# Kernel tuning notes

Measured on AMD Instinct MI355X. Metric: run time of the kernel, lower is better.

Reference implementation:

```python
"""One inference step of a 2-layer YOCO-style hybrid decoder trunk serving a prompt group and a sample group with the same weights.

Layer pattern (DEPTH=2): layer 0 = S5 diagonal state-space mixer (mixer A); layer 1 = LongNet-style dilated sliding-window attention (mixer B) reading ONE shared K/V projected from the residual stream after the last A layer. Every layer also cross-attends (4 heads) into 256 memory tokens. Each layer: one combined input projection -> [mixer input | mixer SiLU gate | memory query | memory SiLU gate], one output projection over [gated mixer out | gated memory out], then DeepNorm post-LayerNorm x <- LN(alpha*x + out).

Inputs:
  x_prompt        (BATCH, SEQ, D_MODEL)
  x_sample        (DEC_BATCH, DEC_SEQ, D_MODEL)
  cache_mem_kv    (DEPTH, DEC_BATCH, N_MEM, 2, MEM_HEADS, HEAD_DIM)   per-layer memory keys/values
  state_ssm_re    (N_A_LAYERS, DEC_BATCH, SSM_GROUPS, SSM_STATE)      S5 state, real part
  state_ssm_im    (N_A_LAYERS, DEC_BATCH, SSM_GROUPS, SSM_STATE)      S5 state, imaginary part
  cache_dil1_kv   (DEC_BATCH, min(128, PAST_LEN), 2, HEADS_PER_GROUP, HEAD_DIM)   last rows of shared K/V, group (128,1)
  cache_dil4_kv   (DEC_BATCH, min(512, PAST_LEN), 2, HEADS_PER_GROUP, HEAD_DIM)   group (512,4)
  cache_dil16_kv  (DEC_BATCH, min(2048, PAST_LEN), 2, HEADS_PER_GROUP, HEAD_DIM)  group (2048,16)
  mem_prompt      (BATCH, N_MEM, D_MODEL)
  weights (see setup_inputs)
Returns the tuple:
  y_prompt        (BATCH, SEQ, D_MODEL)
  y_sample        (DEC_BATCH, DEC_SEQ, D_MODEL)
  mem_kv_prompt   (DEPTH, BATCH, N_MEM, 2, MEM_HEADS, HEAD_DIM)
  ssm_re_prompt, ssm_im_prompt   (N_A_LAYERS, BATCH, SSM_GROUPS, SSM_STATE)
  dil1_kv_prompt  (BATCH, min(128, SEQ), 2, HEADS_PER_GROUP, HEAD_DIM)
  dil4_kv_prompt  (BATCH, min(512, SEQ), 2, HEADS_PER_GROUP, HEAD_DIM)
  dil16_kv_prompt (BATCH, min(2048, SEQ), 2, HEADS_PER_GROUP, HEAD_DIM)
  ssm_re_sample, ssm_im_sample   (N_A_LAYERS, DEC_BATCH, SSM_GROUPS, SSM_STATE)
  dil1_kv_sample  (DEC_BATCH, min(128, PAST_LEN + DEC_SEQ), 2, HEADS_PER_GROUP, HEAD_DIM)
  dil4_kv_sample  (DEC_BATCH, min(512, PAST_LEN + DEC_SEQ), 2, HEADS_PER_GROUP, HEAD_DIM)
  dil16_kv_sample (DEC_BATCH, min(2048, PAST_LEN + DEC_SEQ), 2, HEADS_PER_GROUP, HEAD_DIM)
"""
import math
import jax, jax.numpy as jnp
from jax import lax

D_MODEL = 1024
BATCH = 8
SEQ = 2048
DEPTH = 2
DEC_BATCH = 128
DEC_SEQ = 4
PAST_LEN = 2048

N_A_LAYERS = DEPTH // 2
HEAD_DIM = 64
MIX_WIDTH = 3 * D_MODEL // 4
MEM_WIDTH = D_MODEL - MIX_WIDTH
MEM_HEADS = MEM_WIDTH // HEAD_DIM
N_MEM = 256
SSM_GROUP = 16
SSM_GROUPS = MIX_WIDTH // SSM_GROUP
SSM_STATE = 64
DIL_GROUPS = ((128, 1), (512, 4), (2048, 16))
N_DIL = len(DIL_GROUPS)
ATT_HEADS = MIX_WIDTH // HEAD_DIM
HEADS_PER_GROUP = ATT_HEADS // N_DIL
IN_SPLITS = (MIX_WIDTH, 2 * MIX_WIDTH, 2 * MIX_WIDTH + MEM_WIDTH)
IN_WIDTH = 2 * MIX_WIDTH + 2 * MEM_WIDTH
OUT_WIDTH = MIX_WIDTH + MEM_WIDTH
DEEPNORM_ALPHA = (2.0 * DEPTH) ** 0.25
DEEPNORM_BETA = (8.0 * DEPTH) ** -0.25
LN_EPS = 1e-5
SCALE = HEAD_DIM ** -0.5
NEG_INF = -1e30
DT_MIN, DT_MAX = 1e-3, 1e-1


def layer_norm(x, g, b):
    xf = x.astype(jnp.float32)
    mu = jnp.mean(xf, axis=-1, keepdims=True)
    var = jnp.mean(jnp.square(xf - mu), axis=-1, keepdims=True)
    return ((xf - mu) * lax.rsqrt(var + LN_EPS) * g + b).astype(x.dtype)


def alibi_slopes():
    return 2.0 ** (-8.0 * jnp.arange(1, ATT_HEADS + 1, dtype=jnp.float32) / ATT_HEADS)


def _linear_combine(left, right):
    a_l, b_l = left
    a_r, b_r = right
    return a_l * a_r, a_r * b_l + b_r


def s5_branch(u, h0_re, h0_im, lam_re, lam_im, log_dt, b_re, b_im, c_re, c_im, d_skip, w_glu, b_glu):
    """u: (B,T,MIX_WIDTH); h0: (B,G,P). Returns y (B,T,MIX_WIDTH) and final state (re, im)."""
    f32 = jnp.float32
    Bn, T, _ = u.shape
    lam = lax.complex(jnp.minimum(lam_re.astype(f32), -1e-4), lam_im.astype(f32))
    dt = jnp.exp(log_dt.astype(f32))[:, None]
    lam_bar = jnp.exp(lam * dt)
    b_bar = ((lam_bar - 1.0) / lam)[:, :, None] * lax.complex(b_re.astype(f32), b_im.astype(f32))
    c = lax.complex(c_re.astype(f32), c_im.astype(f32))
    h0 = lax.complex(h0_re.astype(f32), h0_im.astype(f32))
    ug = u.astype(f32).reshape(Bn, T, SSM_GROUPS, SSM_GROUP)
    bu = jnp.einsum('btgc,gpc->btgp', ug.astype(jnp.complex64), b_bar)
    bu = bu.at[:, 0].add(lam_bar * h0)
    a = jnp.broadcast_to(lam_bar, bu.shape)
    _, h = lax.associative_scan(_linear_combine, (a, bu), axis=1)
    y = jnp.real(jnp.einsum('btgp,gcp->btgc', h, c)) + d_skip.astype(f32) * ug
    y = jax.nn.gelu(y.reshape(Bn, T, MIX_WIDTH))
    y = y * jax.nn.sigmoid(y @ w_glu.astype(f32) + b_glu.astype(f32))
    h_last = h[:, -1]
    return y, (jnp.real(h_last), jnp.imag(h_last))


def mem_attention(q, mem_k, mem_v):
    """q: (B,T,MEM_WIDTH); mem_k/mem_v: (B,N_MEM,MEM_HEADS,HEAD_DIM)."""
    Bn, T, _ = q.shape
    q = q.reshape(Bn, T, MEM_HEADS, HEAD_DIM)
    s = jnp.einsum('bthe,bmhe->bhtm', q, mem_k).astype(jnp.float32) * SCALE
    p = jax.nn.softmax(s, axis=-1)
    o = jnp.einsum('bhtm,bmhe->bthe', p.astype(mem_v.dtype), mem_v)
    return o.reshape(Bn, T, MEM_WIDTH)


def _dilated_group_full(q, k, v, slopes, window, dil):
    """Causal dilated window attention over a full sequence. q,k,v: (B,S,H,E).
    Position t reads t - m*dil for m = 0..window/dil. Positions are split by residue mod dil;
    inside each residue stream the pattern is a band of window/dil+1 keys, evaluated in
    blocks of n queries against (previous block, current block)."""
    f32 = jnp.float32
    Bn, S, H, E = q.shape
    n = window // dil
    L = S // dil
    nblk = -(-L // n)
    Lp = nblk * n

    def strided(t, front):
        t = t.reshape(Bn, L, dil, H, E).transpose(0, 2, 1, 3, 4)
        return jnp.pad(t, ((0, 0), (0, 0), (front, Lp - L), (0, 0), (0, 0)))

    def banded(t):
        t = strided(t, n).reshape(Bn, dil, nblk + 1, n, H, E)
        return jnp.concatenate([t[:, :, :-1], t[:, :, 1:]], axis=3)

    qb = strided(q, 0).reshape(Bn, dil, nblk, n, H, E)
    kb, vb = banded(k), banded(v)
    i = jnp.arange(n)[:, None]
    u = jnp.arange(2 * n)[None, :]
    delta = i + n - u
    key_pos = (jnp.arange(nblk)[:, None, None] - 1) * n + u
    valid = (delta >= 0) & (delta <= n) & (key_pos >= 0)
    bias = -slopes.astype(f32)[:, None, None] * (delta * dil).astype(f32)
    s = jnp.einsum('brjihe,brjuhe->brjhiu', qb, kb).astype(f32) * SCALE + bias
    s = jnp.where(valid[:, None], s, NEG_INF)
    lse = jax.nn.logsumexp(s, axis=-1)
    p = jnp.exp(s - lse[..., None])
    o = jnp.einsum('brjhiu,brjuhe->brjihe', p.astype(vb.dtype), vb)
    o = o.reshape(Bn, dil, Lp, H, E)[:, :, :L].transpose(0, 2, 1, 3, 4).reshape(Bn, S, H, E)
    lse = lse.transpose(0, 1, 2, 4, 3).reshape(Bn, dil, Lp, H)[:, :, :L]
    lse = lse.transpose(0, 2, 1, 3).reshape(Bn, S, H)
    return o, lse


def _dilated_group_cached(q, k_new, v_new, buf_k, buf_v, slopes, window, dil):
    """Same attention for new tokens reading a window buffer. q,k_new,v_new: (B,T,H,E);
    buf_k/buf_v: (B,Lb,H,E) holding positions P-Lb..P-1."""
    f32 = jnp.float32
    T = q.shape[1]
    Lb = buf_k.shape[1]
    n = window // dil
    kc = jnp.concatenate([buf_k, k_new], axis=1)
    vc = jnp.concatenate([buf_v, v_new], axis=1)
    dist = jnp.arange(n + 1) * dil
    idx = Lb + jnp.arange(T)[:, None] - dist[None, :]
    valid = idx >= 0
    idx = jnp.maximum(idx, 0)
    kg = kc[:, idx]
    vg = vc[:, idx]
    bias = -slopes.astype(f32)[:, None, None] * dist.astype(f32)
    s = jnp.einsum('bthe,btmhe->bhtm', q, kg).astype(f32) * SCALE + bias
    s = jnp.where(valid, s, NEG_INF)
    lse = jax.nn.logsumexp(s, axis=-1)
    p = jnp.exp(s - lse[..., None])
    o = jnp.einsum('bhtm,btmhe->bthe', p.astype(vg.dtype), vg)
    return o, lse.transpose(0, 2, 1)


def _merge_groups(outs, lses):
    w = jax.nn.softmax(jnp.stack(lses, axis=0), axis=0)
    o = jnp.concatenate([outs[g].astype(jnp.float32) * w[g][..., None] for g in range(N_DIL)], axis=2)
    Bn, T = o.shape[0], o.shape[1]
    return o.reshape(Bn, T, MIX_WIDTH)


def dilated_attention_prompt(q, kv):
    slopes = alibi_slopes()
    outs, lses = [], []
    for g, (win, dil) in enumerate(DIL_GROUPS):
        hs = slice(g * HEADS_PER_GROUP, (g + 1) * HEADS_PER_GROUP)
        o, lse = _dilated_group_full(q[:, :, hs], kv[:, :, 0, hs], kv[:, :, 1, hs], slopes[hs], win, dil)
        outs.append(o)
        lses.append(lse)
    return _merge_groups(outs, lses)


def dilated_attention_sample(q, kv, buffers):
    slopes = alibi_slopes()
    outs, lses = [], []
    for g, (win, dil) in enumerate(DIL_GROUPS):
        hs = slice(g * HEADS_PER_GROUP, (g + 1) * HEADS_PER_GROUP)
        buf = buffers[g]
        o, lse = _dilated_group_cached(q[:, :, hs], kv[:, :, 0, hs], kv[:, :, 1, hs],
                                       buf[:, :, 0], buf[:, :, 1], slopes[hs], win, dil)
        outs.append(o)
        lses.append(lse)
    return _merge_groups(outs, lses)


def mixer_layer(x, mem_k, mem_v, branch, w_in, w_out, ln_g, ln_b):
    proj = x @ w_in
    u, gate, mq, mgate = jnp.split(proj, IN_SPLITS, axis=-1)
    y, aux = branch(u)
    y = y.astype(x.dtype) * jax.nn.silu(gate)
    m = mem_attention(mq, mem_k, mem_v).astype(x.dtype) * jax.nn.silu(mgate)
    out = jnp.concatenate([y, m], axis=-1) @ w_out
    return layer_norm(DEEPNORM_ALPHA * x + out, ln_g, ln_b), aux


def run_trunk(x, mem_kv, h0_re, h0_im, attn_fn, w_in, w_out, ln_g, ln_b, ssm_lambda_re, ssm_lambda_im,
              ssm_log_dt, ssm_b_re, ssm_b_im, ssm_c_re, ssm_c_im, ssm_d, w_glu, b_glu, w_kv_shared):
    h_re, h_im = [], []
    kv = None
    for l in range(DEPTH):
        mem_k, mem_v = mem_kv[l][:, :, 0], mem_kv[l][:, :, 1]
        if l < N_A_LAYERS:
            def branch(u, l=l):
                return s5_branch(u, h0_re[l], h0_im[l], ssm_lambda_re[l], ssm_lambda_im[l], ssm_log_dt[l],
                                 ssm_b_re[l], ssm_b_im[l], ssm_c_re[l], ssm_c_im[l], ssm_d[l], w_glu[l], b_glu[l])
            x, (hr, hi) = mixer_layer(x, mem_k, mem_v, branch, w_in[l], w_out[l], ln_g[l], ln_b[l])
            h_re.append(hr)
            h_im.append(hi)
            if l == N_A_LAYERS - 1:
                Bn, T, _ = x.shape
                kv = (x @ w_kv_shared).reshape(Bn, T, 2, ATT_HEADS, HEAD_DIM)
        else:
            def branch(u, kv=kv):
                Bn, T, _ = u.shape
                return attn_fn(u.reshape(Bn, T, ATT_HEADS, HEAD_DIM), kv), None
            x, _ = mixer_layer(x, mem_k, mem_v, branch, w_in[l], w_out[l], ln_g[l], ln_b[l])
    return x, jnp.stack(h_re, axis=0), jnp.stack(h_im, axis=0), kv


def setup_inputs(seed: int = 0) -> dict:
    key = jax.random.key(seed)
    ks = jax.random.split(key, 28)
    f32 = jnp.float32

    def nrm(k, shape, scale=1.0):
        return jax.random.normal(k, shape, f32) * scale

    win_lens = [min(w, PAST_LEN) for (w, _) in DIL_GROUPS]
    n_idx = jnp.arange(SSM_STATE, dtype=f32)
    return {
        "x_prompt": nrm(ks[0], (BATCH, SEQ, D_MODEL)),
        "x_sample": nrm(ks[1], (DEC_BATCH, DEC_SEQ, D_MODEL)),
        "cache_mem_kv": nrm(ks[2], (DEPTH, DEC_BATCH, N_MEM, 2, MEM_HEADS, HEAD_DIM)),
        "state_ssm_re": nrm(ks[3], (N_A_LAYERS, DEC_BATCH, SSM_GROUPS, SSM_STATE), 0.3),
        "state_ssm_im": nrm(ks[4], (N_A_LAYERS, DEC_BATCH, SSM_GROUPS, SSM_STATE), 0.3),
        "cache_dil1_kv": nrm(ks[5], (DEC_BATCH, win_lens[0], 2, HEADS_PER_GROUP, HEAD_DIM)),
        "cache_dil4_kv": nrm(ks[6], (DEC_BATCH, win_lens[1], 2, HEADS_PER_GROUP, HEAD_DIM)),
        "cache_dil16_kv": nrm(ks[7], (DEC_BATCH, win_lens[2], 2, HEADS_PER_GROUP, HEAD_DIM)),
        "mem_prompt": nrm(ks[8], (BATCH, N_MEM, D_MODEL)),
        "w_in": nrm(ks[9], (DEPTH, D_MODEL, IN_WIDTH), D_MODEL ** -0.5),
        "w_out": nrm(ks[10], (DEPTH, OUT_WIDTH, D_MODEL), OUT_WIDTH ** -0.5 * DEEPNORM_BETA),
        "ln_g": 1.0 + nrm(ks[11], (DEPTH, D_MODEL), 0.01),
        "ln_b": nrm(ks[12], (DEPTH, D_MODEL), 0.01),
        "w_mem_kv": jnp.concatenate([nrm(ks[13], (DEPTH, D_MODEL, MEM_WIDTH), D_MODEL ** -0.5),
                                     nrm(ks[14], (DEPTH, D_MODEL, MEM_WIDTH), D_MODEL ** -0.5 * DEEPNORM_BETA)], axis=-1),
        "ssm_lambda_re": -0.5 + nrm(ks[15], (N_A_LAYERS, SSM_GROUPS, SSM_STATE), 0.01),
        "ssm_lambda_im": math.pi * n_idx + nrm(ks[16], (N_A_LAYERS, SSM_GROUPS, SSM_STATE), 0.01),
        "ssm_log_dt": jax.random.uniform(ks[17], (N_A_LAYERS, SSM_GROUPS), f32, math.log(DT_MIN), math.log(DT_MAX)),
        "ssm_b_re": nrm(ks[18], (N_A_LAYERS, SSM_GROUPS, SSM_STATE, SSM_GROUP), (2 * SSM_GROUP) ** -0.5),
        "ssm_b_im": nrm(ks[19], (N_A_LAYERS, SSM_GROUPS, SSM_STATE, SSM_GROUP), (2 * SSM_GROUP) ** -0.5),
        "ssm_c_re": nrm(ks[20], (N_A_LAYERS, SSM_GROUPS, SSM_GROUP, SSM_STATE), 0.5),
        "ssm_c_im": nrm(ks[21], (N_A_LAYERS, SSM_GROUPS, SSM_GROUP, SSM_STATE), 0.5),
        "ssm_d": nrm(ks[22], (N_A_LAYERS, SSM_GROUPS, SSM_GROUP)),
        "w_glu": nrm(ks[23], (N_A_LAYERS, MIX_WIDTH, MIX_WIDTH), MIX_WIDTH ** -0.5),
        "b_glu": nrm(ks[24], (N_A_LAYERS, MIX_WIDTH), 0.01),
        "w_kv_shared": jnp.concatenate([nrm(ks[25], (D_MODEL, MIX_WIDTH), D_MODEL ** -0.5),
                                        nrm(ks[26], (D_MODEL, MIX_WIDTH), D_MODEL ** -0.5 * DEEPNORM_BETA)], axis=-1),
    }


def reference(x_prompt, x_sample, cache_mem_kv, state_ssm_re, state_ssm_im, cache_dil1_kv, cache_dil4_kv,
              cache_dil16_kv, mem_prompt, w_in, w_out, ln_g, ln_b, w_mem_kv, ssm_lambda_re, ssm_lambda_im,
              ssm_log_dt, ssm_b_re, ssm_b_im, ssm_c_re, ssm_c_im, ssm_d, w_glu, b_glu, w_kv_shared):
    weights = (w_in, w_out, ln_g, ln_b, ssm_lambda_re, ssm_lambda_im, ssm_log_dt, ssm_b_re, ssm_b_im,
               ssm_c_re, ssm_c_im, ssm_d, w_glu, b_glu, w_kv_shared)

    Bp = x_prompt.shape[0]
    mem_kv_prompt = jnp.einsum('bmd,ldk->lbmk', mem_prompt, w_mem_kv).reshape(
        DEPTH, Bp, N_MEM, 2, MEM_HEADS, HEAD_DIM)
    zeros = jnp.zeros((N_A_LAYERS, Bp, SSM_GROUPS, SSM_STATE), jnp.float32)
    y_prompt, ssm_re_prompt, ssm_im_prompt, kv_p = run_trunk(
        x_prompt, mem_kv_prompt, zeros, zeros, dilated_attention_prompt, *weights)
    S = kv_p.shape[1]
    win_p = [kv_p[:, S - min(win, S):, :, g * HEADS_PER_GROUP:(g + 1) * HEADS_PER_GROUP]
             for g, (win, _) in enumerate(DIL_GROUPS)]
    dil1_kv_prompt, dil4_kv_prompt, dil16_kv_prompt = win_p

    buffers = (cache_dil1_kv, cache_dil4_kv, cache_dil16_kv)

    def attn_sample(q, kv):
        return dilated_attention_sample(q, kv, buffers)

    y_sample, ssm_re_sample, ssm_im_sample, kv_s = run_trunk(
        x_sample, cache_mem_kv, state_ssm_re, state_ssm_im, attn_sample, *weights)
    win_s = []
    for g, (win, _) in enumerate(DIL_GROUPS):
        full = jnp.concatenate([buffers[g], kv_s[:, :, :, g * HEADS_PER_GROUP:(g + 1) * HEADS_PER_GROUP]], axis=1)
        keep = min(win, full.shape[1])
        win_s.append(full[:, full.shape[1] - keep:])
    dil1_kv_sample, dil4_kv_sample, dil16_kv_sample = win_s

    return (y_prompt, y_sample, mem_kv_prompt, ssm_re_prompt, ssm_im_prompt, dil1_kv_prompt, dil4_kv_prompt,
            dil16_kv_prompt, ssm_re_sample, ssm_im_sample, dil1_kv_sample, dil4_kv_sample, dil16_kv_sample)
```

## Files before the change

### kernel.hip

```cpp
#include <hip/hip_runtime.h>
#include <cstdio>
#include <cstdint>
#include <math.h>
namespace pg8 {
#define PG8_LAS __attribute__((address_space(3)))
typedef unsigned short bf16_t;
typedef short bf16x8 __attribute__((ext_vector_type(8)));
typedef float f32x4 __attribute__((ext_vector_type(4)));
typedef float f32x2 __attribute__((ext_vector_type(2)));
typedef unsigned u32x4 __attribute__((ext_vector_type(4)));
typedef unsigned u32x2 __attribute__((ext_vector_type(2)));
constexpr int BM = 256, BK = 64, HALF = 128, HTB = HALF * BK * 2, STAGE_BYTES = 8 * HTB, NXCD = 8, WGM = 8;

__host__ __device__ __forceinline__ int lds_byte(int r, int c) { const int st = (r >> 4) * 2 + (c >> 5), rr = r & 15, cc = c & 31, ob = rr * 64 + cc * 2; return st * 1024 + (ob ^ (((ob >> 9) & 1) << 5)); }
__host__ __device__ __forceinline__ void stage_rc(int b, int& R, int& C) { const int st = b / 1024, sb = b % 1024, swz = sb ^ (((sb >> 9) & 1) << 5); R = (st >> 1) * 16 + swz / 64; C = (st & 1) * 32 + (swz % 64) / 2; }
__host__ __device__ __forceinline__ int perm32(int rho) { const int n = rho >> 4, i = rho & 15; return 8 * (i >> 2) + 4 * n + (i & 3); }

struct Unit { int pm, pn, gb; };
struct Gemm { const bf16_t* A; const bf16_t* Bt; int lda, ldb, K; size_t bsA, bsB; };

struct StaticOrder {
    int nM, nN, nwg, G, c;
    __device__ __forceinline__ void init(int M, int N, int G_, int c_) { nM = M / BM; nN = N / BM; nwg = nM * nN; G = G_; c = c_; }
    __device__ __forceinline__ bool next(int i, Unit& u) const {
        const long L = (long)i * G + c; if (L >= nwg) return false;
        int wgid = (int)L; { const int q = nwg / NXCD, r = nwg % NXCD, xcd = wgid % NXCD, off = wgid / NXCD; wgid = (xcd < r ? xcd * (q + 1) : r * (q + 1) + (xcd - r) * q) + off; }
        const int nig = WGM * nN, gid = wgid / nig, fm = gid * WGM, gsz = (nM - fm) < WGM ? (nM - fm) : WGM;
        u.pm = fm + ((wgid % nig) % gsz); u.pn = (wgid % nig) / gsz; u.gb = 0; return true;
    }
};
struct BatchOrder {
    int nM, nwg, G, c;
    __device__ __forceinline__ void init(int nB, int nM_, int G_, int c_) { nM = nM_; nwg = nB * nM_; G = G_; c = c_; }
    __device__ __forceinline__ bool next(int i, Unit& u) const { const long L = (long)i * G + c; if (L >= nwg) return false; u.gb = (int)L / nM; u.pm = (int)L % nM; u.pn = 0; return true; }
};

__device__ __forceinline__ unsigned cvt_pk_bf16(float lo, float hi) { unsigned r; asm volatile("v_cvt_pk_bf16_f32 %0, %1, %2" : "=v"(r) : "v"(lo), "v"(hi)); return r; }
__device__ __forceinline__ float bf_lo(unsigned w) { return __uint_as_float(w << 16); }
__device__ __forceinline__ float bf_hi(unsigned w) { return __uint_as_float(w & 0xffff0000u); }

template <class Epi, class Sched, bool ALIGN_EPI>
__device__ __forceinline__ void gemm_phase(PG8_LAS unsigned char* lds, const Gemm g, const Sched& S, const Epi& E, const int wid  ) {
    int lane_ = (int)__builtin_amdgcn_mbcnt_hi(~0u, __builtin_amdgcn_mbcnt_lo(~0u, 0u)); asm volatile("" : "+v"(lane_));
    const int lane = lane_, tid = wid * 64 + lane, wr = wid >> 2, wc = wid & 3, fr = lane & 15, fq = lane >> 4;
    const int K = g.K, nt = K / BK;
    unsigned voffA[2], voffB[2];
#pragma unroll
    for (int i = 0; i < 2; ++i) { int R, C; stage_rc(tid * 16 + i * 8192, R, C); const int Rb = Epi::PERM ? ((R & ~31) + perm32(R & 31)) : R;
        voffA[i] = (unsigned)(R * g.lda + C) * 2u; voffB[i] = (unsigned)(Rb * g.ldb + C) * 2u; }
    const size_t kstep = (size_t)(BK * 2);
    const size_t hstepA = (size_t)HALF * g.lda * 2, hstepB = (size_t)HALF * g.ldb * 2;
    const size_t tstepA = 2 * hstepA, tstepB = 2 * hstepB;
    const unsigned ldsw = (unsigned)wid * 1024u;
    const int aoff = lds_byte(wr * 64 + fr, fq * 8), boff = lds_byte(wc * 32 + fr, fq * 8);
#define PG8_SA(b, h) (((b) * 2 + (h)) * HTB)
#define PG8_SB(b, h) ((4 + (b) * 2 + (h)) * HTB)
#define PG8_STAGE(bufoff, gbase, voff) do { _Pragma("unroll") for (int _i = 0; _i < 2; ++_i) \
        __builtin_amdgcn_global_load_lds((const unsigned*)((const char*)(gbase) + (voff)[_i]), (PG8_LAS unsigned*)(lds + (bufoff) + ldsw + _i * 8192), 16, 0, 0); } while (0)
#define PG8_LDA(dst, b, h) do { _Pragma("unroll") for (int m = 0; m < 4; ++m) _Pragma("unroll") for (int k = 0; k < 2; ++k) dst[m][k] = *(const PG8_LAS bf16x8*)(lds + PG8_SA(b, h) + aoff + m * 2048 + k * 1024); } while (0)
#define PG8_LDB(dst, b, h) do { _Pragma("unroll") for (int n = 0; n < 2; ++n) _Pragma("unroll") for (int k = 0; k < 2; ++k) dst[n][k] = *(const PG8_LAS bf16x8*)(lds + PG8_SB(b, h) + boff + n * 2048 + k * 1024); } while (0)
#define PG8_MMA(ai, bj, At, Bt) do { __builtin_amdgcn_s_setprio(1); _Pragma("unroll") for (int m = 0; m < 4; ++m) _Pragma("unroll") for (int n = 0; n < 2; ++n) _Pragma("unroll") for (int k = 0; k < 2; ++k) \
        acc[ai][bj][m][n] = __builtin_amdgcn_mfma_f32_16x16x32_bf16(Bt[n][k], At[m][k], acc[ai][bj][m][n], 0, 0, 0); __builtin_amdgcn_s_setprio(0); } while (0)
#define PG8_WAIT_V(n) asm volatile("s_waitcnt vmcnt(" #n ")" ::: "memory")
#define PG8_WAIT_L(n) asm volatile("s_waitcnt lgkmcnt(" #n ")" ::: "memory")
#define PG8_BAR __builtin_amdgcn_s_barrier()
#define PG8_SCHED __builtin_amdgcn_sched_barrier(0)
#define PG8_APTR(u) ((const char*)g.A + ((size_t)(u).gb * g.bsA) * 2 + (size_t)(u).pm * tstepA)
#define PG8_BPTR(u) ((const char*)g.Bt + ((size_t)(u).gb * g.bsB) * 2 + (size_t)(u).pn * tstepB)
    Unit cur, nxt; int ui = 0;
    if (!S.next(0, cur)) return;
    f32x4 acc[2][2][4][2];
#pragma unroll
    for (int a = 0; a < 2; ++a)
#pragma unroll
        for (int b = 0; b < 2; ++b)
#pragma unroll
            for (int m = 0; m < 4; ++m)
#pragma unroll
                for (int n = 0; n < 2; ++n) acc[a][b][m][n] = (f32x4){0.f, 0.f, 0.f, 0.f};
    bf16x8 At[4][2], B0[2][2], B1[2][2];
    const char* cA = PG8_APTR(cur); const char* cB = PG8_BPTR(cur);
    PG8_STAGE(PG8_SB(0, 0), cB, voffB); PG8_STAGE(PG8_SB(0, 1), cB + hstepB, voffB); PG8_STAGE(PG8_SA(0, 0), cA, voffA); PG8_STAGE(PG8_SA(0, 1), cA + hstepA, voffA);
    if (wr == 1) PG8_BAR;
    PG8_WAIT_V(2); PG8_BAR;
    PG8_STAGE(PG8_SB(1, 0), cB + kstep, voffB); PG8_STAGE(PG8_SA(1, 0), cA + kstep, voffA); PG8_STAGE(PG8_SB(1, 1), cB + hstepB + kstep, voffB);
    PG8_WAIT_V(6); PG8_BAR;
    for (;;) {
        const bool has_next = S.next(ui + 1, nxt);
        const char* nA = has_next ? PG8_APTR(nxt) : cA; const char* nB = has_next ? PG8_BPTR(nxt) : cB;
        for (int t = 0; t < nt; t += 2) {
            const bool last = (t == nt - 2);
            const char* a1 = cA + (size_t)(t + 1) * kstep;
            const char* a2 = last ? nA : cA + (size_t)(t + 2) * kstep; const char* b2 = last ? nB : cB + (size_t)(t + 2) * kstep;
            const char* a3 = a2 + kstep; const char* b3 = b2 + kstep;
            PG8_LDB(B0, 0, 0); PG8_LDB(B1, 0, 1); PG8_SCHED; PG8_LDA(At, 0, 0); PG8_STAGE(PG8_SA(1, 1), a1 + hstepA, voffA);
            PG8_WAIT_V(8); PG8_WAIT_L(0); PG8_BAR; PG8_MMA(0, 0, At, B0); PG8_MMA(0, 1, At, B1); PG8_BAR; PG8_SCHED;
            PG8_LDA(At, 0, 1); PG8_STAGE(PG8_SB(0, 0), b2, voffB); PG8_STAGE(PG8_SB(0, 1), b2 + hstepB, voffB); PG8_STAGE(PG8_SA(0, 0), a2, voffA);
            PG8_WAIT_V(8); PG8_WAIT_L(0); PG8_BAR; PG8_MMA(1, 0, At, B0); PG8_MMA(1, 1, At, B1); PG8_BAR; PG8_SCHED;
            PG8_LDB(B0, 1, 0); PG8_LDB(B1, 1, 1); PG8_SCHED; PG8_LDA(At, 1, 0); PG8_STAGE(PG8_SA(0, 1), a2 + hstepA, voffA);
            PG8_WAIT_V(8); PG8_WAIT_L(0); PG8_BAR; PG8_MMA(0, 0, At, B0); PG8_MMA(0, 1, At, B1); PG8_BAR; PG8_SCHED;
            PG8_LDA(At, 1, 1); PG8_STAGE(PG8_SB(1, 0), b3, voffB); PG8_STAGE(PG8_SB(1, 1), b3 + hstepB, voffB); PG8_STAGE(PG8_SA(1, 0), a3, voffA);
            PG8_WAIT_V(8); PG8_WAIT_L(0); PG8_BAR; PG8_MMA(1, 0, At, B0); PG8_MMA(1, 1, At, B1); PG8_BAR; PG8_SCHED;
        }
        if constexpr (ALIGN_EPI) { if (wr == 0) PG8_BAR; }
        E(acc, cur, wr, wc, fr, fq);
        if (!has_next) break;
#pragma unroll
        for (int a = 0; a < 2; ++a)
#pragma unroll
            for (int b = 0; b < 2; ++b)
#pragma unroll
                for (int m = 0; m < 4; ++m)
#pragma unroll
                    for (int n = 0; n < 2; ++n) acc[a][b][m][n] = (f32x4){0.f, 0.f, 0.f, 0.f};
        cur = nxt; cA = nA; cB = nB; ++ui;
        if constexpr (ALIGN_EPI) { if (wr == 1) PG8_BAR; }
    }
    PG8_WAIT_V(0);
    if constexpr (!ALIGN_EPI) { if (wr == 0) PG8_BAR; }
    PG8_BAR;
#undef PG8_SA
#undef PG8_SB
#undef PG8_STAGE
#undef PG8_LDA
#undef PG8_LDB
#undef PG8_MMA
#undef PG8_WAIT_V
#undef PG8_WAIT_L
#undef PG8_BAR
#undef PG8_SCHED
#undef PG8_APTR
#undef PG8_BPTR
}
}
constexpr int NWAVES = 8;
constexpr int DM = 1024, BP = 8, SEQ = 2048, BS = 128, TS = 4;
constexpr int MP = BP * SEQ, MS = BS * TS, MT = MP + MS;
constexpr int INW = 2048, MIX = 768, NMEM = 256, NG = 48, NP = 64, NC = 16, NH = 12;
constexpr int PRW = 1280;
constexpr int KVW = 3584;
constexpr int UGK = 384;
constexpr float ALPHA = 1.41421356237309515f, LN_EPS = 1e-5f;
constexpr size_t O_Y = 0, O_MEMKV = 17301504, O_SRE_P = 19398656, O_SIM_P = 19423232, O_D1P = 19447808, O_D4P = 19972096,
                 O_D16P = 22069248, O_SRE_S = 30457856, O_SIM_S = 30851072, O_D1S = 31244288, O_D4S = 39632896, O_D16S = 73187328;
constexpr size_t MiB = 1u << 20;
constexpr size_t WS_CTL = 0, CTL_ZERO_BYTES = 1 * MiB;
constexpr size_t WS_WIN0 = 1 * MiB;
constexpr size_t WS_WB1 = 5 * MiB;
constexpr size_t WS_WOUT0 = 12 * MiB;
constexpr size_t WS_WOUT1 = 14 * MiB;
constexpr size_t WS_WGLU = 16 * MiB;
constexpr size_t WS_WMEM = 18 * MiB;
constexpr size_t WS_MEMB = 20 * MiB;
constexpr size_t WS_PT = 24 * MiB;
constexpr size_t WS_TQ = 30 * MiB;
constexpr size_t WS_TAB = 39 * MiB;
constexpr size_t WS_MKVB = 40 * MiB;
constexpr size_t WS_XB = 44 * MiB;
constexpr size_t WS_UGH = 78 * MiB;
constexpr size_t WS_US = 114 * MiB;
constexpr size_t WS_PROJR = 115 * MiB;
constexpr size_t WS_SST = 157 * MiB;
constexpr size_t WS_Y = 181 * MiB;
constexpr size_t WS_A1 = 206 * MiB;
constexpr size_t WS_R = 240 * MiB;
constexpr size_t WS_X1 = 307 * MiB;
constexpr size_t WS_X1B = 374 * MiB;
constexpr size_t WS_KVP = 408 * MiB;
constexpr size_t WS_ATT = 524 * MiB;
constexpr size_t WS_LSE = 549 * MiB;
constexpr size_t WS_END = 551 * MiB;
constexpr int TB_L16R = 0, TB_L16I = 3072, TB_LBR = 6144, TB_LBI = 9216, TB_BBR = 12288, TB_BBI = 12288 + 49152;
constexpr int CW_BAR = 4096;

constexpr int RING_OFF = 0, RING_BYTES = 131072;
constexpr int LDSCTL_OFF = RING_BYTES, MISC_OFF = LDSCTL_OFF + 320;
constexpr int LDS_BYTES = 147456;

#define GAS __attribute__((address_space(1)))
#define LAS __attribute__((address_space(3)))
typedef unsigned short bf16;
typedef unsigned v4u __attribute__((ext_vector_type(4)));
typedef unsigned v2u __attribute__((ext_vector_type(2)));
typedef float f32x4 __attribute__((ext_vector_type(4)));
typedef short bf16x8 __attribute__((ext_vector_type(8)));
typedef GAS unsigned gu32;
#define RLX_AGENT __ATOMIC_RELAXED, __HIP_MEMORY_SCOPE_AGENT
#define LDS_WAIT() asm volatile("s_waitcnt lgkmcnt(0)" ::: "memory")
#define VM_WAIT() asm volatile("s_waitcnt vmcnt(0)" ::: "memory")
__device__ __forceinline__ unsigned f2bf(float f) { unsigned u = __builtin_bit_cast(unsigned, f); return (u + 0x7fffu + ((u >> 16) & 1u)) >> 16; }
__device__ __forceinline__ unsigned pk2(float lo, float hi) { return f2bf(lo) | (f2bf(hi) << 16); }
__device__ __forceinline__ float bf2f(unsigned short h) { return __uint_as_float((unsigned)h << 16); }

__device__ __forceinline__ int lane_id() { int l = (int)__builtin_amdgcn_mbcnt_hi(~0u, __builtin_amdgcn_mbcnt_lo(~0u, 0u)); asm volatile("" : "+v"(l)); return l; }
#define XB_TMO      128
#define XB_XCNT(j)  (256  + 64 * (j))
#define XB_XSUB(j)  (1280 + 64 * (j))
#define XB_XGEN(j)  (2304 + 64 * (j))
#define XB_TOP      3328
#define XB_TOPGEN   3392
#define XCD_BAR_WORDS 3456
#define XB_SPIN_CAP (1u << 18)
__device__ __forceinline__ unsigned xb_ld(unsigned* p)              { return __hip_atomic_load(p, __ATOMIC_RELAXED, __HIP_MEMORY_SCOPE_AGENT); }
__device__ __forceinline__ unsigned xb_add(unsigned* p, unsigned v) { return __hip_atomic_fetch_add(p, v, __ATOMIC_RELAXED, __HIP_MEMORY_SCOPE_AGENT); }
__device__ __forceinline__ unsigned xb_xcc_id() { return (unsigned)__builtin_amdgcn_s_getreg((3 << 11) | 20) & 0xFu; }
#define XB_SPIN(cond, bar) do { unsigned _sp = 0; while (cond) { __builtin_amdgcn_s_sleep(1); \
    if ((++_sp & 255u) == 0u) { if (xb_ld(&(bar)[XB_TMO])) break; if (_sp > XB_SPIN_CAP) { atomicAdd(&(bar)[XB_TMO], 1u); break; } } } } while (0)
struct XcdBarrier { unsigned* bar; unsigned x; volatile LAS unsigned* st; };
__device__ __forceinline__ XcdBarrier xcd_barrier_post(unsigned* bar, volatile LAS unsigned* st, int wave) {
    XcdBarrier b; b.bar = bar; b.x = xb_xcc_id(); b.st = st;
    if (wave == 0 && lane_id() == 0) (void)xb_add(&bar[XB_XCNT(b.x)], 1u);
    return b;
}
__device__ __forceinline__ void xcd_barrier_complete(unsigned* bar, unsigned x, unsigned& nloc, unsigned& nx) {
    const unsigned G = gridDim.x * gridDim.y * gridDim.z;
    unsigned sum, cnt, mine, sp = 0u;
    for (;;) {
        sum = 0u; cnt = 0u; mine = 0u;
#pragma unroll
        for (unsigned j = 0; j < 16; ++j) { const unsigned c = xb_ld(&bar[XB_XCNT(j)]); sum += c; cnt += (c > 0u) ? 1u : 0u; mine = (j == x) ? c : mine; }
        if (sum == G) break;
        __builtin_amdgcn_s_sleep(1);
        if ((++sp & 255u) == 0u) { if (xb_ld(&bar[XB_TMO])) break; if (sp > XB_SPIN_CAP) { atomicAdd(&bar[XB_TMO], 1u); break; } }
    }
    nloc = mine > 0u ? mine : 1u; nx = cnt > 0u ? cnt : 1u;
}
__device__ __forceinline__ void xcd_barrier(const XcdBarrier& b, int wave) {
    asm volatile("s_waitcnt vmcnt(0)" ::: "memory");
    __syncthreads();
    if (wave == 0 && lane_id() == 0) {
        unsigned* bar = b.bar;
        __builtin_amdgcn_s_waitcnt(0);
        unsigned nloc = b.st[0], nx = b.st[1];
        if (nloc == 0u) { xcd_barrier_complete(bar, b.x, nloc, nx); b.st[0] = nloc; b.st[1] = nx; }
        const unsigned old = xb_add(&bar[XB_XSUB(b.x)], 1u);
        const unsigned gen = old / nloc;
        if (old + 1u == (gen + 1u) * nloc) {
            __builtin_amdgcn_fence(__ATOMIC_RELEASE, "agent");
            asm volatile("s_waitcnt vmcnt(0)" ::: "memory");
            const unsigned og = xb_add(&bar[XB_TOP], 1u);
            const unsigned tg = og / nx;
            if (og + 1u == (tg + 1u) * nx) xb_add(&bar[XB_TOPGEN], 1u);
            else XB_SPIN(xb_ld(&bar[XB_TOPGEN]) == tg, bar);
            __builtin_amdgcn_fence(__ATOMIC_ACQUIRE, "agent");
            xb_add(&bar[XB_XGEN(b.x)], 1u);
            asm volatile("s_waitcnt vmcnt(0)" ::: "memory");
        } else {
            XB_SPIN(xb_ld(&bar[XB_XGEN(b.x)]) == gen, bar);
            __builtin_amdgcn_fence(__ATOMIC_ACQUIRE, "agent");
            asm volatile("s_waitcnt vmcnt(0)" ::: "memory");
        }
    }
    __syncthreads();
}

struct Frame {
    LAS unsigned char* lds;
    volatile LAS unsigned* MISC;
    gu32* ctl;
    int wave;
    int vcu, G;
    unsigned char* ws;
    float* out;
};
__device__ __forceinline__ float wave_sum(float v) {
#pragma unroll
    for (int o = 1; o < 64; o <<= 1) v += __shfl_xor(v, o);
    return v;
}
__device__ __forceinline__ float wave_max(float v) {
#pragma unroll
    for (int o = 1; o < 64; o <<= 1) v = fmaxf(v, __shfl_xor(v, o));
    return v;
}
__device__ __forceinline__ int opaque_i(int x) { asm volatile("" : "+v"(x)); return x; }
#define TID_OF(F) ((F).wave * 64 + lane_id())
__device__ __forceinline__ void p0_transpose_item(const float* W, int K, int N, bf16* WT, int row_off, LAS float* scr, int item, int lane) {
    const int nblk = N / 32, kb = item / nblk, nb = item % nblk, k0 = 64 * kb, n0 = 32 * nb;
#pragma unroll 8
    for (int i = 0; i < 32; ++i) { const int kk = 2 * i + (lane >> 5); scr[kk * 33 + (lane & 31)] = W[(size_t)(k0 + kk) * N + n0 + (lane & 31)]; }
    LDS_WAIT(); asm volatile("" ::: "memory");
    const int c = lane & 7;
#pragma unroll
    for (int j = 0; j < 4; ++j) { const int n = (lane >> 3) + 8 * j; const LAS float* s = scr + (8 * c) * 33 + n;
        v4u o; o.x = pk2(s[0 * 33], s[1 * 33]); o.y = pk2(s[2 * 33], s[3 * 33]); o.z = pk2(s[4 * 33], s[5 * 33]); o.w = pk2(s[6 * 33], s[7 * 33]);
        *(GAS v4u*)(WT + (size_t)(row_off + n0 + n) * K + k0 + 8 * c) = o; }
    LDS_WAIT(); asm volatile("" ::: "memory");
}
__device__ __forceinline__ void row_to_bf16(const float* xrow, bf16* orow, int lane) {
    const GAS f32x4* xr = (const GAS f32x4*)xrow + lane;
    GAS unsigned long long* o8 = (GAS unsigned long long*)orow + lane;
#pragma unroll
    for (int j = 0; j < 4; ++j) { const f32x4 v = xr[64 * j]; o8[64 * j] = (unsigned long long)pk2(v.x, v.y) | ((unsigned long long)pk2(v.z, v.w) << 32); }
}
__device__ __forceinline__ void s5_tables_group(int g, const float* lam_re, const float* lam_im, const float* log_dt, const float* b_re, const float* b_im,
                                                const float* c_re, const float* c_im, const float* dsk, bf16* PT, bf16* TQ, float* TAB, LAS float* L, int tid) {
    LAS float* pwr = L;
    LAS float* pwi = L + 1088;
    LAS float* cre = L + 2176;
    LAS float* cim = L + 3200;
    LAS float* bbr = L + 4224;
    LAS float* bbi = L + 5248;
    LAS float* dk = L + 6272;
    LAS float* Kd = L + 6288;
    {
        const int p = tid & 63, dd = tid >> 6, gp = g * 64 + p;
        const double lr = fmin((double)lam_re[gp], -1e-4), li = (double)lam_im[gp], dt = exp((double)log_dt[g]);
        for (int d = dd; d <= 16; d += 8) {
            const double mag = exp((double)d * lr * dt), ang = (double)d * li * dt;
            pwr[d * 64 + p] = (float)(mag * cos(ang)); pwi[d * 64 + p] = (float)(mag * sin(ang));
            if (d == 16) { TAB[TB_L16R + gp] = (float)(mag * cos(ang)); TAB[TB_L16I + gp] = (float)(mag * sin(ang)); }
            if (d == 1) { TAB[TB_LBR + gp] = (float)(mag * cos(ang)); TAB[TB_LBI + gp] = (float)(mag * sin(ang)); }
        }
        if (dd == 0) {
            const double mag = exp(lr * dt), ang = li * dt, zr = mag * cos(ang), zi = mag * sin(ang);
            const double a = zr - 1.0, b = zi, den = lr * lr + li * li;
            const double cr = (a * lr + b * li) / den, ci = (b * lr - a * li) / den;
            for (int c = 0; c < 16; ++c) {
                const double br = b_re[gp * 16 + c], bi = b_im[gp * 16 + c];
                const float vr = (float)(cr * br - ci * bi), vi = (float)(cr * bi + ci * br);
                bbr[p * 16 + c] = vr; bbi[p * 16 + c] = vi;
                TAB[TB_BBR + gp * 16 + c] = vr; TAB[TB_BBI + gp * 16 + c] = vi;
            }
        }
        for (int i = tid; i < 1024; i += 512) { cre[i] = c_re[g * 1024 + i]; cim[i] = c_im[g * 1024 + i]; }
        if (tid < 16) dk[tid] = dsk[g * 16 + tid];
    }
    __syncthreads();
    for (int r = 0; r < 8; ++r) {
        const int idx = tid + 512 * r, d = idx >> 8, c = (idx >> 4) & 15, c2 = idx & 15;
        float s = 0.f;
        for (int p = 0; p < 64; ++p) {
            const float zr = cre[c * 64 + p] * pwr[d * 64 + p] - cim[c * 64 + p] * pwi[d * 64 + p];
            const float zi = cre[c * 64 + p] * pwi[d * 64 + p] + cim[c * 64 + p] * pwr[d * 64 + p];
            s += zr * bbr[p * 16 + c2] - zi * bbi[p * 16 + c2];
        }
        Kd[idx] = s;
    }
    __syncthreads();
    bf16* tq = TQ + (size_t)g * 256 * 384;
    for (int q = tid; q < 256 * 48; q += 512) {
        const int row = q / 48, kc = (q % 48) * 8, j = row >> 4, c = row & 15;
        float v[8];
        if (kc < 256) {
            const int i = kc >> 4, c0 = kc & 15;
#pragma unroll
            for (int e = 0; e < 8; ++e) { float x = 0.f; if (i <= j) { x = Kd[((j - i) << 8) + (c << 4) + c0 + e]; if (i == j && c == c0 + e) x += dk[c]; } v[e] = x; }
        } else {
            const int n0 = kc - 256;
#pragma unroll
            for (int e = 0; e < 8; ++e) { const int n = n0 + e, p = n & 63;
                const float zr = cre[c * 64 + p] * pwr[(j + 1) * 64 + p] - cim[c * 64 + p] * pwi[(j + 1) * 64 + p];
                const float zi = cre[c * 64 + p] * pwi[(j + 1) * 64 + p] + cim[c * 64 + p] * pwr[(j + 1) * 64 + p];
                v[e] = n < 64 ? zr : -zi; }
        }
        v4u o; o.x = pk2(v[0], v[1]); o.y = pk2(v[2], v[3]); o.z = pk2(v[4], v[5]); o.w = pk2(v[6], v[7]);
        *(GAS v4u*)(tq + (size_t)row * 384 + kc) = o;
    }
    bf16* pt = PT + (size_t)g * 256 * 256;
    for (int q = tid; q < 256 * 32; q += 512) {
        const int n = q >> 5, kc = (q & 31) * 8, i = kc >> 4, c0 = kc & 15, p = n & 63;
        float v[8];
#pragma unroll
        for (int e = 0; e < 8; ++e) {
            float x = 0.f;
            if (n < 128) { const float ar = pwr[(15 - i) * 64 + p], ai = pwi[(15 - i) * 64 + p], br = bbr[p * 16 + c0 + e], bi = bbi[p * 16 + c0 + e];
                x = n < 64 ? (ar * br - ai * bi) : (ar * bi + ai * br); }
            v[e] = x;
        }
        v4u o; o.x = pk2(v[0], v[1]); o.y = pk2(v[2], v[3]); o.z = pk2(v[4], v[5]); o.w = pk2(v[6], v[7]);
        *(GAS v4u*)(pt + (size_t)n * 256 + kc) = o;
    }
    __syncthreads();
}
template <int UNR>
__device__ __forceinline__ void copy_cache(const float* buf, float* out, int win, int wg, int nwg, int tid) {
    const long per_b = (long)(win - 4) * 128;
    const long ppb = per_b / 512;
    const long total = ppb * BS;
    for (long p0 = (long)wg * UNR; p0 < total; p0 += (long)nwg * UNR) {
        f32x4 v[UNR];
#pragma unroll
        for (int u = 0; u < UNR; ++u) { const long p = p0 + u; if (p < total) { const long b = p / ppb, r = (p % ppb) * 512 + tid;
            v[u] = __builtin_nontemporal_load((const f32x4*)buf + b * (long)win * 128 + 512 + r); } }
#pragma unroll
        for (int u = 0; u < UNR; ++u) { const long p = p0 + u; if (p < total) { const long b = p / ppb, r = (p % ppb) * 512 + tid;
            __builtin_nontemporal_store(v[u], (f32x4*)out + b * (long)win * 128 + r); } }
    }
}
__device__ __forceinline__ void p0_prologue(Frame& F, const float* const* in) {
    const int gw = F.vcu * NWAVES + F.wave, NGW = F.G * NWAVES;
    const int lane = lane_id();
    if (F.vcu < NG)
        s5_tables_group(F.vcu, in[14], in[15], in[16], in[17], in[18], in[19], in[20], in[21], (bf16*)(F.ws + WS_PT), (bf16*)(F.ws + WS_TQ), (float*)(F.ws + WS_TAB),
                        (LAS float*)(F.lds + RING_OFF), TID_OF(F));
    LAS float* scr = (LAS float*)(F.lds + RING_OFF + F.wave * 16384);
    constexpr int I0 = 16 * 64, I1 = 16 * 48, I2 = 16 * 64, I3 = 16 * 32, I4 = 16 * 32, I5 = 12 * 24, I6 = 16 * 16, I7 = 16 * 16;
    constexpr int NITEMS = I0 + I1 + I2 + I3 + I4 + I5 + I6 + I7;
    const float* w_in = in[9]; const float* w_out = in[10]; const float* w_mem = in[13]; const float* w_glu = in[22]; const float* w_kv = in[24];
    for (int it = gw; it < NITEMS; it += NGW) {
        int r = it;
        if (r < I0) { p0_transpose_item(w_in, 1024, 2048, (bf16*)(F.ws + WS_WIN0), 0, scr, r, lane); continue; } r -= I0;
        if (r < I1) { p0_transpose_item(w_kv, 1024, 1536, (bf16*)(F.ws + WS_WB1), 0, scr, r, lane); continue; } r -= I1;
        if (r < I2) { p0_transpose_item(w_in + (size_t)1024 * 2048, 1024, 2048, (bf16*)(F.ws + WS_WB1), 1536, scr, r, lane); continue; } r -= I2;
        if (r < I3) { p0_transpose_item(w_out, 1024, 1024, (bf16*)(F.ws + WS_WOUT0), 0, scr, r, lane); continue; } r -= I3;
        if (r < I4) { p0_transpose_item(w_out + (size_t)1024 * 1024, 1024, 1024, (bf16*)(F.ws + WS_WOUT1), 0, scr, r, lane); continue; } r -= I4;
        if (r < I5) { p0_transpose_item(w_glu, 768, 768, (bf16*)(F.ws + WS_WGLU), 0, scr, r, lane); continue; } r -= I5;
        if (r < I6) { p0_transpose_item(w_mem, 1024, 512, (bf16*)(F.ws + WS_WMEM), 0, scr, r, lane); continue; } r -= I6;
        p0_transpose_item(w_mem + (size_t)1024 * 512, 1024, 512, (bf16*)(F.ws + WS_WMEM), 512, scr, r, lane);
    }
    for (int m = gw; m < MT + BP * NMEM; m += NGW) {
        if (m < MP) row_to_bf16(in[0] + (size_t)m * DM, (bf16*)(F.ws + WS_XB) + (size_t)m * DM, lane);
        else if (m < MT) row_to_bf16(in[1] + (size_t)(m - MP) * DM, (bf16*)(F.ws + WS_XB) + (size_t)m * DM, lane);
        else row_to_bf16(in[8] + (size_t)(m - MT) * DM, (bf16*)(F.ws + WS_MEMB) + (size_t)(m - MT) * DM, lane);
    }
}

struct EpiProj0 {
    static constexpr bool PERM = true;
    bf16* UGH; bf16* US; bf16* PROJR;
    __device__ __forceinline__ void operator()(const pg8::f32x4 (&acc)[2][2][4][2], const pg8::Unit& u, int wr, int wc, int fr, int fq) const {
        const int row0 = u.pm * 256 + wr * 64 + fr, col0 = u.pn * 256 + wc * 32 + 8 * fq;
#pragma unroll
        for (int ai = 0; ai < 2; ++ai)
#pragma unroll
            for (int m = 0; m < 4; ++m) {
                const int row = row0 + ai * 128 + m * 16;
#pragma unroll
                for (int bj = 0; bj < 2; ++bj) {
                    const int col = col0 + bj * 128;
                    const pg8::f32x4 v0 = acc[ai][bj][m][0], v1 = acc[ai][bj][m][1];
                    pg8::u32x4 w; w.x = pg8::cvt_pk_bf16(v0[0], v0[1]); w.y = pg8::cvt_pk_bf16(v0[2], v0[3]); w.z = pg8::cvt_pk_bf16(v1[0], v1[1]); w.w = pg8::cvt_pk_bf16(v1[2], v1[3]);
                    bf16* dst;
                    if (u.pn < 3) {
                        if (u.pm < 64) { const int b = row >> 11, t = row & 2047, g = col >> 4;
                            dst = UGH + ((size_t)(g * 1024 + b * 128 + (t >> 4)) * UGK + (t & 15) * 16 + (col & 15)); }
                        else dst = US + (size_t)(row - MP) * MIX + col;
                    } else dst = PROJR + (size_t)row * PRW + (col - MIX);
                    *(pg8::u32x4*)dst = w;
                }
            }
    }
};
struct EpiMemKV {
    static constexpr bool PERM = false;
    float* out; bf16* MKVB;
    __device__ __forceinline__ void operator()(const pg8::f32x4 (&acc)[2][2][4][2], const pg8::Unit& u, int wr, int wc, int fr, int fq) const {
        const int row0 = u.pm * 256 + wr * 64 + fr, col0 = u.pn * 256 + wc * 32 + 4 * fq;
#pragma unroll
        for (int ai = 0; ai < 2; ++ai)
#pragma unroll
            for (int m = 0; m < 4; ++m) {
                const int row = row0 + ai * 128 + m * 16;
#pragma unroll
                for (int bj = 0; bj < 2; ++bj)
#pragma unroll
                    for (int n = 0; n < 2; ++n) {
                        const int col = col0 + bj * 128 + n * 16, l = col >> 9, k = col & 511;
                        const size_t idx = ((size_t)l * 2048 + row) * 512 + k;
                        const pg8::f32x4 v = acc[ai][bj][m][n];
                        *(pg8::f32x4*)(out + O_MEMKV + idx) = v;
                        pg8::u32x2 w; w.x = pg8::cvt_pk_bf16(v[0], v[1]); w.y = pg8::cvt_pk_bf16(v[2], v[3]);
                        *(pg8::u32x2*)(MKVB + idx) = w;
                    }
            }
    }
};
__device__ __forceinline__ float fast_sigmoid(float x) { return __builtin_amdgcn_rcpf(1.f + __builtin_amdgcn_exp2f(-1.4426950408889634f * x)); }
__device__ __forceinline__ float fast_silu(float x) { return x * fast_sigmoid(x); }
__device__ __forceinline__ float fast_gelu_tanh(float x) { const float z = 0.7978845608028654f * (x + 0.044715f * x * x * x); return x * fast_sigmoid(2.f * z); }
struct EpiS {
    static constexpr bool PERM = false;
    float* SST;
    __device__ __forceinline__ void operator()(const pg8::f32x4 (&acc)[2][2][4][2], const pg8::Unit& u, int wr, int wc, int fr, int fq) const {
        const int row0 = u.pm * 256 + wr * 64 + fr, col0 = wc * 32 + 4 * fq;
#pragma unroll
        for (int ai = 0; ai < 2; ++ai)
#pragma unroll
            for (int m = 0; m < 4; ++m) {
                const int row = row0 + ai * 128 + m * 16;
#pragma unroll
                for (int n = 0; n < 2; ++n) *(pg8::f32x4*)(SST + ((size_t)(u.gb * 1024 + row) * 128 + col0 + n * 16)) = acc[ai][0][m][n];
            }
    }
};
__device__ __forceinline__ void s5_carry_scan(const pg8::Unit& u, const float* __restrict__ SST, bf16* __restrict__ UGH, const float* __restrict__ TAB, float* __restrict__ out, int tid) {
    if (tid < 128) {
        const int bl = tid >> 6, p = tid & 63, g = u.gb, b = 2 * u.pm + bl;
        const float lr = TAB[TB_L16R + g * 64 + p], li = TAB[TB_L16I + g * 64 + p];
        float hr = 0.f, hi = 0.f;
        const float* s = SST + (size_t)(g * 1024 + b * 128) * 128 + p;
        bf16* h = UGH + (size_t)(g * 1024 + b * 128) * UGK + 256 + p;
        float cr[16], ci[16], nr_[16], ni_[16];
#pragma unroll
        for (int j = 0; j < 16; ++j) { cr[j] = s[(size_t)j * 128]; ci[j] = s[(size_t)j * 128 + 64]; }
#pragma unroll 1
        for (int k0 = 0; k0 < 128; k0 += 16) {
            if (k0 + 16 < 128) {
#pragma unroll
                for (int j = 0; j < 16; ++j) { nr_[j] = s[(size_t)(k0 + 16 + j) * 128]; ni_[j] = s[(size_t)(k0 + 16 + j) * 128 + 64]; }
            }
#pragma unroll
            for (int j = 0; j < 16; ++j) {
                h[(size_t)(k0 + j) * UGK] = (bf16)f2bf(hr); h[(size_t)(k0 + j) * UGK + 64] = (bf16)f2bf(hi);
                const float nr = lr * hr - li * hi + cr[j], ni = lr * hi + li * hr + ci[j];
                hr = nr; hi = ni;
            }
#pragma unroll
            for (int j = 0; j < 16; ++j) { cr[j] = nr_[j]; ci[j] = ni_[j]; }
        }
        out[O_SRE_P + (size_t)(b * 48 + g) * 64 + p] = hr; out[O_SIM_P + (size_t)(b * 48 + g) * 64 + p] = hi;
    }
}
struct EpiY {
    static constexpr bool PERM = true;
    bf16* Y;
    __device__ __forceinline__ void operator()(const pg8::f32x4 (&acc)[2][2][4][2], const pg8::Unit& u, int wr, int wc, int fr, int fq) const {
        const int row0 = u.pm * 256 + wr * 64 + fr, col0 = wc * 32 + 8 * fq;
#pragma unroll
        for (int ai = 0; ai < 2; ++ai)
#pragma unroll
            for (int m = 0; m < 4; ++m) {
                const int R = row0 + ai * 128 + m * 16, b = R >> 7, k = R & 127;
#pragma unroll
                for (int bj = 0; bj < 2; ++bj) {
                    const int col = col0 + bj * 128, j = col >> 4, c0 = col & 15;
                    const pg8::f32x4 v0 = acc[ai][bj][m][0], v1 = acc[ai][bj][m][1];
                    pg8::u32x4 w;
                    w.x = pg8::cvt_pk_bf16(fast_gelu_tanh(v0[0]), fast_gelu_tanh(v0[1])); w.y = pg8::cvt_pk_bf16(fast_gelu_tanh(v0[2]), fast_gelu_tanh(v0[3]));
                    w.z = pg8::cvt_pk_bf16(fast_gelu_tanh(v1[0]), fast_gelu_tanh(v1[1])); w.w = pg8::cvt_pk_bf16(fast_gelu_tanh(v1[2]), fast_gelu_tanh(v1[3]));
                    *(pg8::u32x4*)(Y + ((size_t)(b * 2048 + k * 16 + j) * MIX + u.gb * 16 + c0)) = w;
                }
            }
    }
};
__device__ __forceinline__ void s5_sample_task(int b, int g, const float* const* in, const float* TAB, const bf16* US, bf16* Y, float* out, int lane) {
    const int gp = g * 64 + lane;
    const float lr = TAB[TB_LBR + gp], li = TAB[TB_LBI + gp];
    float br[16], bi[16], cr[16], ci[16];
#pragma unroll
    for (int q = 0; q < 4; ++q) { const f32x4 a = *(const f32x4*)(TAB + TB_BBR + gp * 16 + 4 * q), c = *(const f32x4*)(TAB + TB_BBI + gp * 16 + 4 * q);
        br[4 * q] = a.x; br[4 * q + 1] = a.y; br[4 * q + 2] = a.z; br[4 * q + 3] = a.w; bi[4 * q] = c.x; bi[4 * q + 1] = c.y; bi[4 * q + 2] = c.z; bi[4 * q + 3] = c.w; }
#pragma unroll
    for (int c = 0; c < 16; ++c) { cr[c] = in[19][(size_t)(g * 16 + c) * 64 + lane]; ci[c] = in[20][(size_t)(g * 16 + c) * 64 + lane]; }
    float hr = in[3][(size_t)(b * 48 + g) * 64 + lane], hi = in[4][(size_t)(b * 48 + g) * 64 + lane];
    float v[64];
#pragma unroll
    for (int t = 0; t < 4; ++t) {
        const bf16* up = US + (size_t)(b * 4 + t) * MIX + g * 16;
        const v4u u0 = *(const v4u*)up, u1 = *(const v4u*)(up + 8);
        float uu[16];
        uu[0] = pg8::bf_lo(u0.x); uu[1] = pg8::bf_hi(u0.x); uu[2] = pg8::bf_lo(u0.y); uu[3] = pg8::bf_hi(u0.y); uu[4] = pg8::bf_lo(u0.z); uu[5] = pg8::bf_hi(u0.z); uu[6] = pg8::bf_lo(u0.w); uu[7] = pg8::bf_hi(u0.w);
        uu[8] = pg8::bf_lo(u1.x); uu[9] = pg8::bf_hi(u1.x); uu[10] = pg8::bf_lo(u1.y); uu[11] = pg8::bf_hi(u1.y); uu[12] = pg8::bf_lo(u1.z); uu[13] = pg8::bf_hi(u1.z); uu[14] = pg8::bf_lo(u1.w); uu[15] = pg8::bf_hi(u1.w);
        float bur = 0.f, bui = 0.f;
#pragma unroll
        for (int c = 0; c < 16; ++c) { bur += br[c] * uu[c]; bui += bi[c] * uu[c]; }
        const float nr = lr * hr - li * hi + bur, ni = lr * hi + li * hr + bui;
        hr = nr; hi = ni;
#pragma unroll
        for (int c = 0; c < 16; ++c) v[t * 16 + c] = cr[c] * hr - ci[c] * hi;
    }
    out[O_SRE_S + (size_t)(b * 48 + g) * 64 + lane] = hr; out[O_SIM_S + (size_t)(b * 48 + g) * 64 + lane] = hi;
#define TR_STEP(N, MSK, SH) { const bool bit = (lane >> SH) & 1; _Pragma("unroll") for (int i = 0; i < N / 2; ++i) { const float send = bit ? v[i] : v[i + N / 2]; const float keep = bit ? v[i + N / 2] : v[i]; v[i] = keep + __shfl_xor(send, MSK); } }
    TR_STEP(64, 32, 5) TR_STEP(32, 16, 4) TR_STEP(16, 8, 3) TR_STEP(8, 4, 2) TR_STEP(4, 2, 1) TR_STEP(2, 1, 0)
#undef TR_STEP
    const int t = lane >> 4, c = lane & 15;
    const float uv = bf2f(US[(size_t)(b * 4 + t) * MIX + g * 16 + c]);
    const float y = v[0] + in[21][g * 16 + c] * uv;
    Y[(size_t)(MP + b * 4 + t) * MIX + g * 16 + c] = (bf16)f2bf(fast_gelu_tanh(y));
}
struct EpiGlu {
    static constexpr bool PERM = true;
    const bf16* Y; const bf16* PROJR; const float* b_glu; bf16* A1;
    __device__ __forceinline__ void operator()(const pg8::f32x4 (&acc)[2][2][4][2], const pg8::Unit& u, int wr, int wc, int fr, int fq) const {
        const int row0 = u.pm * 256 + wr * 64 + fr, col0 = u.pn * 256 + wc * 32 + 8 * fq;
#pragma unroll
        for (int bj = 0; bj < 2; ++bj) {
            const int col = col0 + bj * 128;
            const pg8::f32x4 b0 = *(const pg8::f32x4*)(b_glu + col), b1 = *(const pg8::f32x4*)(b_glu + col + 4);
#pragma unroll
            for (int ai = 0; ai < 2; ++ai)
#pragma unroll
                for (int m = 0; m < 4; ++m) {
                    const int row = row0 + ai * 128 + m * 16;
                    const pg8::u32x4 yv = *(const pg8::u32x4*)(Y + (size_t)row * MIX + col);
                    const pg8::u32x4 gv = *(const pg8::u32x4*)(PROJR + (size_t)row * PRW + col);
                    const pg8::f32x4 z0 = acc[ai][bj][m][0] + b0, z1 = acc[ai][bj][m][1] + b1;
                    float o[8];
                    o[0] = pg8::bf_lo(yv.x) * fast_sigmoid(z0[0]) * fast_silu(pg8::bf_lo(gv.x)); o[1] = pg8::bf_hi(yv.x) * fast_sigmoid(z0[1]) * fast_silu(pg8::bf_hi(gv.x));
                    o[2] = pg8::bf_lo(yv.y) * fast_sigmoid(z0[2]) * fast_silu(pg8::bf_lo(gv.y)); o[3] = pg8::bf_hi(yv.y) * fast_sigmoid(z0[3]) * fast_silu(pg8::bf_hi(gv.y));
                    o[4] = pg8::bf_lo(yv.z) * fast_sigmoid(z1[0]) * fast_silu(pg8::bf_lo(gv.z)); o[5] = pg8::bf_hi(yv.z) * fast_sigmoid(z1[1]) * fast_silu(pg8::bf_hi(gv.z));
                    o[6] = pg8::bf_lo(yv.w) * fast_sigmoid(z1[2]) * fast_silu(pg8::bf_lo(gv.w)); o[7] = pg8::bf_hi(yv.w) * fast_sigmoid(z1[3]) * fast_silu(pg8::bf_hi(gv.w));
                    pg8::u32x4 w; w.x = pg8::cvt_pk_bf16(o[0], o[1]); w.y = pg8::cvt_pk_bf16(o[2], o[3]); w.z = pg8::cvt_pk_bf16(o[4], o[5]); w.w = pg8::cvt_pk_bf16(o[6], o[7]);
                    *(pg8::u32x4*)(A1 + (size_t)row * DM + col) = w;
                }
        }
    }
};

typedef float f32x16 __attribute__((ext_vector_type(16)));
typedef short v4i16_t __attribute__((ext_vector_type(4)));
__device__ __forceinline__ void pv_tile(f32x16 (&o)[2], const f32x16& p, const LAS unsigned char* vl, int lane) {
    const int hh = lane >> 5, gq = lane >> 4, q = (lane & 15) >> 2, pp = lane & 3;
    const LAS unsigned char* base = vl + (4 * hh + q) * 128 + (16 * (gq & 1) + 4 * pp) * 2;
#pragma unroll
    for (int s = 0; s < 2; ++s) {
        pg8::u32x4 pw; pw.x = pg8::cvt_pk_bf16(p[8 * s + 0], p[8 * s + 1]); pw.y = pg8::cvt_pk_bf16(p[8 * s + 2], p[8 * s + 3]);
        pw.z = pg8::cvt_pk_bf16(p[8 * s + 4], p[8 * s + 5]); pw.w = pg8::cvt_pk_bf16(p[8 * s + 6], p[8 * s + 7]);
        const bf16x8 pa = __builtin_bit_cast(bf16x8, pw);
#pragma unroll
        for (int db = 0; db < 2; ++db) {
            const v4i16_t lo = __builtin_amdgcn_ds_read_tr16_b64_v4i16((LAS v4i16_t*)(base + (16 * s) * 128 + db * 64));
            const v4i16_t hi = __builtin_amdgcn_ds_read_tr16_b64_v4i16((LAS v4i16_t*)(base + (16 * s + 8) * 128 + db * 64));
            const bf16x8 vf = (bf16x8){lo[0], lo[1], lo[2], lo[3], hi[0], hi[1], hi[2], hi[3]};
            o[db] = __builtin_amdgcn_mfma_f32_32x32x16_bf16(pa, vf, o[db], 0, 0, 0);
        }
    }
}
__device__ __forceinline__ float half_max(float v) { return fmaxf(v, __shfl_xor(v, 32)); }
__device__ __forceinline__ float half_sum(float v) { return v + __shfl_xor(v, 32); }
__device__ __forceinline__ void load_kfrag(bf16x8 (&kf)[4], const bf16* krow, int hh) {
#pragma unroll
    for (int ks = 0; ks < 4; ++ks) kf[ks] = *(const bf16x8*)(krow + 16 * ks + 8 * hh);
}
__device__ __forceinline__ f32x16 qk_mma(const bf16x8 (&kf)[4], const bf16x8 (&qf)[4]) {
    f32x16 acc = {};
#pragma unroll
    for (int ks = 0; ks < 4; ++ks) acc = __builtin_amdgcn_mfma_f32_32x32x16_bf16(kf[ks], qf[ks], acc, 0, 0, 0);
    return acc;
}
template <class VRow> __device__ __forceinline__ void load_v_tile(v4u (&tmp)[4], const VRow& vrow, int lane) {
#pragma unroll
    for (int i = 0; i < 4; ++i) { const int piece = lane + 64 * i, key = piece >> 3, ch = piece & 7; tmp[i] = *(const v4u*)(vrow(key) + ch * 8); }
}
__device__ __forceinline__ void write_v_tile(LAS unsigned char* vl, const v4u (&tmp)[4], int lane) {
#pragma unroll
    for (int i = 0; i < 4; ++i) *(LAS v4u*)(vl + (lane + 64 * i) * 16) = tmp[i];
}
__device__ __forceinline__ float red16(float d) { d += __shfl_xor(d, 1); d += __shfl_xor(d, 2); d += __shfl_xor(d, 4); d += __shfl_xor(d, 8); return d; }
__device__ __forceinline__ float max16(float d) { d = fmaxf(d, __shfl_xor(d, 1)); d = fmaxf(d, __shfl_xor(d, 2)); d = fmaxf(d, __shfl_xor(d, 4)); d = fmaxf(d, __shfl_xor(d, 8)); return d; }
__device__ __forceinline__ f32x4 bf4_to_f4(v2u w) { return (f32x4){pg8::bf_lo(w.x), pg8::bf_hi(w.x), pg8::bf_lo(w.y), pg8::bf_hi(w.y)}; }
constexpr int SCP = 264;

__device__ __forceinline__ void mem_attn_prompt_task(int b, int h, int qblk, const bf16* qbase, const bf16* gbase, int qpitch, const bf16* mkv  ,
                                                     bf16* A1, LAS unsigned char* vl, int lane_in) {
    const int lane = lane_id(); (void)lane_in;
    const int qi = lane & 31, hh = lane >> 5;
    const size_t qrow = (size_t)b * SEQ + qblk * 32 + qi;
    bf16x8 qf[4];
#pragma unroll
    for (int ks = 0; ks < 4; ++ks) qf[ks] = *(const bf16x8*)(qbase + qrow * qpitch + h * 64 + 16 * ks + 8 * hh);
    const bf16* kb = mkv + (size_t)qi * 512 + h * 64;
    float mx = -1e30f;
    {
        bf16x8 kf[4], kn[4];
        load_kfrag(kf, kb, hh);
#pragma unroll 1
        for (int kt = 0; kt < 8; ++kt) {
            if (kt + 1 < 8) load_kfrag(kn, kb + (size_t)(kt + 1) * 32 * 512, hh);
            const f32x16 st = qk_mma(kf, qf);
#pragma unroll
            for (int r = 0; r < 16; ++r) mx = fmaxf(mx, st[r]);
#pragma unroll
            for (int ks = 0; ks < 4; ++ks) kf[ks] = kn[ks];
        }
    }
    mx = half_max(mx);
    const float c2 = 0.125f * 1.4426950408889634f;
    float l = 0.f;
    f32x16 o[2] = {};
    {
        bf16x8 kf[4], kn[4]; v4u vt[4], vn[4];
        load_kfrag(kf, kb, hh);
        load_v_tile(vt, [&](int key) { return mkv + (size_t)key * 512 + 256 + h * 64; }, lane);
#pragma unroll 1
        for (int kt = 0; kt < 8; ++kt) {
            if (kt + 1 < 8) { load_kfrag(kn, kb + (size_t)(kt + 1) * 32 * 512, hh);
                              load_v_tile(vn, [&](int key) { return mkv + (size_t)((kt + 1) * 32 + key) * 512 + 256 + h * 64; }, lane); }
            f32x16 st = qk_mma(kf, qf);
#pragma unroll
            for (int r = 0; r < 16; ++r) { const float e = __builtin_amdgcn_exp2f((st[r] - mx) * c2); st[r] = e; l += e; }
            write_v_tile(vl, vt, lane);
            LDS_WAIT();
            pv_tile(o, st, vl, lane);
            LDS_WAIT();
#pragma unroll
            for (int ks = 0; ks < 4; ++ks) { kf[ks] = kn[ks]; vt[ks] = vn[ks]; }
        }
    }
    l = half_sum(l);
    const float il = 1.f / l;
#pragma unroll
    for (int r = 0; r < 16; ++r) {
        const int q = (r & 3) + 8 * (r >> 2) + 4 * hh;
        const float ilq = __shfl(il, q);
        const size_t row = (size_t)b * SEQ + qblk * 32 + q;
#pragma unroll
        for (int db = 0; db < 2; ++db) {
            const int d = db * 32 + qi;
            const float gate = bf2f(gbase[row * qpitch + h * 64 + d]);
            A1[row * DM + MIX + h * 64 + d] = (bf16)f2bf(o[db][r] * ilq * fast_silu(gate));
        }
    }
}
__device__ __forceinline__ void mem_attn_sample_wg(int srow, const bf16* qbase, const bf16* gbase, int qpitch, const float* cache_l  ,
                                                   bf16* A1, LAS float* scs, LAS f32x4* red, int wave) {
    const int lane = lane_id();
    const size_t row = (size_t)MP + srow;
    const float* kvu = cache_l + (size_t)(srow / TS) * NMEM * 512 + (size_t)wave * 512;
    const int l4 = lane * 4, li = lane & 15;
    LAS float* sch = scs + (lane >> 4) * SCP;
    const float c2 = 0.125f * 1.4426950408889634f;
    f32x4 q4 = bf4_to_f4(*(const v2u*)(qbase + row * qpitch + l4)); q4 = q4 * c2;
    {
        f32x4 kk[32];
#pragma unroll
        for (int i = 0; i < 32; ++i) kk[i] = *(const f32x4*)(kvu + (size_t)i * 8 * 512 + l4);
#pragma unroll
        for (int i = 0; i < 32; ++i) { const float d = red16(q4.x * kk[i].x + q4.y * kk[i].y + q4.z * kk[i].z + q4.w * kk[i].w); if (li == (i & 15)) sch[wave + 8 * i] = d; }
    }
    LDS_WAIT(); __syncthreads();
    float mx = -1e30f;
#pragma unroll
    for (int i = 0; i < NMEM / 16; ++i) mx = fmaxf(mx, sch[li + 16 * i]);
    mx = max16(mx);
    float sum = 0.f;
#pragma unroll
    for (int i = 0; i < NMEM / 16; ++i) sum += __builtin_amdgcn_exp2f(sch[li + 16 * i] - mx);
    sum = red16(sum);
    f32x4 o4 = {0.f, 0.f, 0.f, 0.f};
    {
        f32x4 vv[32];
#pragma unroll
        for (int i = 0; i < 32; ++i) vv[i] = *(const f32x4*)(kvu + (size_t)i * 8 * 512 + 256 + l4);
#pragma unroll
        for (int i = 0; i < 32; ++i) o4 = o4 + vv[i] * __builtin_amdgcn_exp2f(sch[wave + 8 * i] - mx);
    }
    red[wave * 64 + lane] = o4;
    LDS_WAIT(); __syncthreads();
    if (wave == 0) {
        f32x4 o = red[lane];
#pragma unroll
        for (int w = 1; w < 8; ++w) o = o + red[w * 64 + lane];
        const float inv = 1.f / sum;
        const f32x4 g4 = bf4_to_f4(*(const v2u*)(gbase + row * qpitch + l4));
        v2u w2; w2.x = pk2(o.x * inv * fast_silu(g4.x), o.y * inv * fast_silu(g4.y)); w2.y = pk2(o.z * inv * fast_silu(g4.z), o.w * inv * fast_silu(g4.w));
        *(v2u*)(A1 + row * DM + MIX + l4) = w2;
    }
    LDS_WAIT(); __syncthreads();
}
__device__ __forceinline__ void mem_attn_phase(Frame& F, int flags, int layer, const bf16* qbase, const bf16* gbase, int qpitch, const float* cache_mem, bf16* A1) {
    LDS_WAIT(); __syncthreads();
    if (!(flags & 2))
    for (int srow = F.vcu; srow < MS; srow += F.G)
        mem_attn_sample_wg(srow, qbase, gbase, qpitch, cache_mem + (size_t)layer * BS * NMEM * 512, A1, (LAS float*)(F.lds + RING_OFF), (LAS f32x4*)(F.lds + RING_OFF + 8192), F.wave);
    const int gw = F.vcu * NWAVES + F.wave, NGW = F.G * NWAVES;
    LAS unsigned char* wl = F.lds + RING_OFF + F.wave * 16384;
    const bf16* mkvb = (const bf16*)(F.ws + WS_MKVB) + (size_t)layer * BP * NMEM * 512;
    constexpr int NT_P = BP * 4 * (SEQ / 32);
    if (!(flags & 4))
    for (int tp = gw; tp < NT_P; tp += NGW) {
        const int qblk = tp % (SEQ / 32), bh = tp / (SEQ / 32), h = bh & 3, b = bh >> 2;
        mem_attn_prompt_task(b, h, qblk, qbase, gbase, qpitch, mkvb + (size_t)b * NMEM * 512, A1, wl, 0);
    }
}
struct EpiR {
    static constexpr bool PERM = false;
    const float* xa; const float* xb; float* R;
    __device__ __forceinline__ void operator()(const pg8::f32x4 (&acc)[2][2][4][2], const pg8::Unit& u, int wr, int wc, int fr, int fq) const {
        const int row0 = u.pm * 256 + wr * 64 + fr, col0 = u.pn * 256 + wc * 32 + 4 * fq;
        const float* xs = u.pm < 64 ? xa + (size_t)row0 * DM : xb + (size_t)(row0 - MP) * DM;
#pragma unroll
        for (int ai = 0; ai < 2; ++ai)
#pragma unroll
            for (int m = 0; m < 4; ++m) {
                const size_t ro = (size_t)(ai * 128 + m * 16) * DM;
#pragma unroll
                for (int bj = 0; bj < 2; ++bj)
#pragma unroll
                    for (int n = 0; n < 2; ++n) {
                        const int col = col0 + bj * 128 + n * 16;
                        const pg8::f32x4 xv = *(const pg8::f32x4*)(xs + ro + col);
                        *(pg8::f32x4*)(R + (size_t)row0 * DM + ro + col) = xv * ALPHA + acc[ai][bj][m][n];
                    }
            }
    }
};
__device__ __forceinline__ void ln_phase(Frame& F, const float* R, const float* gam, const float* bet, float* o32, bf16* ob) {
    const int gw = F.vcu * NWAVES + F.wave, NGW = F.G * NWAVES;
    const int lane_ = lane_id();
    f32x4 gv[4], bv[4];
#pragma unroll
    for (int j = 0; j < 4; ++j) { gv[j] = *((const f32x4*)gam + lane_ + 64 * j); bv[j] = *((const f32x4*)bet + lane_ + 64 * j); }
    for (int m = gw; m < MT; m += NGW) {
        const f32x4* xr = (const f32x4*)(R + (size_t)m * DM) + lane_;
        f32x4 v[4]; float s = 0.f;
#pragma unroll
        for (int j = 0; j < 4; ++j) { v[j] = xr[64 * j]; s += (v[j].x + v[j].y) + (v[j].z + v[j].w); }
        const float mean = wave_sum(s) * (1.f / DM); float s2 = 0.f;
#pragma unroll
        for (int j = 0; j < 4; ++j) { v[j] = v[j] - mean; s2 += (v[j].x * v[j].x + v[j].y * v[j].y) + (v[j].z * v[j].z + v[j].w * v[j].w); }
        const float rstd = 1.f / sqrtf(wave_sum(s2) * (1.f / DM) + LN_EPS);
#pragma unroll
        for (int j = 0; j < 4; ++j) {
            const f32x4 o = v[j] * rstd * gv[j] + bv[j];
            *((f32x4*)(o32 + (size_t)m * DM) + lane_ + 64 * j) = o;
            if (ob) { v2u w; w.x = pk2(o.x, o.y); w.y = pk2(o.z, o.w); *((v2u*)(ob + (size_t)m * DM) + lane_ + 64 * j) = w; }
        }
    }
}
struct EpiKVQ {
    static constexpr bool PERM = true;
    bf16* KVP; float* out;
    __device__ __forceinline__ void operator()(const pg8::f32x4 (&acc)[2][2][4][2], const pg8::Unit& u, int wr, int wc, int fr, int fq) const {
        const int row0 = u.pm * 256 + wr * 64 + fr, colt = wc * 32 + 8 * fq;
        const bool iskv = u.pn < 6;
        const int s = u.pn >= 3 ? 1 : 0, g = u.pn - 3 * s;
        const int win = g == 0 ? 128 : (g == 1 ? 512 : 2048);
        const size_t obase_p = g == 0 ? O_D1P : (g == 1 ? O_D4P : O_D16P), obase_s = g == 0 ? O_D1S : (g == 1 ? O_D4S : O_D16S);
#pragma unroll
        for (int ai = 0; ai < 2; ++ai)
#pragma unroll
            for (int m = 0; m < 4; ++m) {
                const int row = row0 + ai * 128 + m * 16;
#pragma unroll
                for (int bj = 0; bj < 2; ++bj) {
                    const int ct = colt + bj * 128;
                    const pg8::f32x4 v0 = acc[ai][bj][m][0], v1 = acc[ai][bj][m][1];
                    pg8::u32x4 w; w.x = pg8::cvt_pk_bf16(v0[0], v0[1]); w.y = pg8::cvt_pk_bf16(v0[2], v0[3]); w.z = pg8::cvt_pk_bf16(v1[0], v1[1]); w.w = pg8::cvt_pk_bf16(v1[2], v1[3]);
                    *(pg8::u32x4*)(KVP + (size_t)row * KVW + u.pn * 256 + ct) = w;
                    if (iskv) {
                        float* dst = nullptr;
                        if (u.pm < 64) { const int b = row >> 11, t = row & 2047;
                            if (t >= SEQ - win) dst = out + obase_p + ((size_t)(b * win + (t - (SEQ - win))) * 2 + s) * 256 + ct; }
                        else { const int rs = row - MP, b = rs >> 2, t = rs & 3;
                            dst = out + obase_s + ((size_t)(b * win + (win - 4 + t)) * 2 + s) * 256 + ct; }
                        if (dst) { *(pg8::f32x4*)dst = v0; *(pg8::f32x4*)(dst + 4) = v1; }
                    }
                }
            }
    }
};
__device__ __forceinline__ void dil_attn_prompt_task(int b, int h, int x, const bf16* KVP, bf16* ATT, float* LSE, LAS unsigned char* vl, int lane_in) {
    const int lane = lane_id(); (void)lane_in;
    const int qi = lane & 31, hh = lane >> 5, g = h >> 2;
    const int dil = g == 0 ? 1 : (g == 1 ? 4 : 16), nb = (SEQ / 32) / dil;
    const int r = x / nb, i0 = (x % nb) * 32;
    const float slope2 = __builtin_amdgcn_exp2f(-8.0f * (float)(h + 1) / 12.0f) * (float)dil * 1.4426950408889634f;
    const float c2 = 0.125f * 1.4426950408889634f;
    const bf16* base = KVP + (size_t)b * SEQ * KVW + h * 64;
    const size_t qrow = (size_t)(r + dil * (i0 + qi)) * KVW;
    bf16x8 qf[4];
#pragma unroll
    for (int ks = 0; ks < 4; ++ks) qf[ks] = *(const bf16x8*)(base + qrow + 1536 + 16 * ks + 8 * hh);
    const int kt0 = i0 >= 128 ? 0 : (128 - i0) / 32;
    const int ik0 = i0 - 128 + qi;
    float mx = -1e30f;
    {
        bf16x8 kf[4], kn[4];
        load_kfrag(kf, base + (size_t)(r + dil * (ik0 + 32 * kt0)) * KVW, hh);
#pragma unroll 1
        for (int kt = kt0; kt < 5; ++kt) {
            if (kt + 1 < 5) load_kfrag(kn, base + (size_t)(r + dil * (ik0 + 32 * (kt + 1))) * KVW, hh);
            const f32x16 st = qk_mma(kf, qf);
#pragma unroll
            for (int rr = 0; rr < 16; ++rr) {
                const int kk = (rr & 3) + 8 * (rr >> 2) + 4 * hh, m = qi + 128 - 32 * kt - kk;
                const float s2 = st[rr] * c2 - slope2 * (float)m;
                mx = (m >= 0 && m <= 128) ? fmaxf(mx, s2) : mx;
            }
#pragma unroll
            for (int ks = 0; ks < 4; ++ks) kf[ks] = kn[ks];
        }
    }
    mx = half_max(mx);
    float l = 0.f;
    f32x16 o[2] = {};
    {
        bf16x8 kf[4], kn[4]; v4u vt[4], vn[4];
        load_kfrag(kf, base + (size_t)(r + dil * (ik0 + 32 * kt0)) * KVW, hh);
        { const int ikb = i0 - 128 + 32 * kt0; load_v_tile(vt, [&](int key) { return base + (size_t)(r + dil * (ikb + key)) * KVW + 768; }, lane); }
#pragma unroll 1
        for (int kt = kt0; kt < 5; ++kt) {
            if (kt + 1 < 5) { load_kfrag(kn, base + (size_t)(r + dil * (ik0 + 32 * (kt + 1))) * KVW, hh);
                              const int ikb = i0 - 128 + 32 * (kt + 1); load_v_tile(vn, [&](int key) { return base + (size_t)(r + dil * (ikb + key)) * KVW + 768; }, lane); }
            f32x16 st = qk_mma(kf, qf);
#pragma unroll
            for (int rr = 0; rr < 16; ++rr) {
                const int kk = (rr & 3) + 8 * (rr >> 2) + 4 * hh, m = qi + 128 - 32 * kt - kk;
                const float e = (m >= 0 && m <= 128) ? __builtin_amdgcn_exp2f(st[rr] * c2 - slope2 * (float)m - mx) : 0.f;
                st[rr] = e; l += e;
            }
            write_v_tile(vl, vt, lane);
            LDS_WAIT();
            pv_tile(o, st, vl, lane);
            LDS_WAIT();
#pragma unroll
            for (int ks = 0; ks < 4; ++ks) { kf[ks] = kn[ks]; vt[ks] = vn[ks]; }
        }
    }
    l = half_sum(l);
    const float il = 1.f / l;
    if (hh == 0) LSE[((size_t)b * SEQ + r + dil * (i0 + qi)) * NH + h] = mx + __builtin_amdgcn_logf(l);
#pragma unroll
    for (int rr = 0; rr < 16; ++rr) {
        const int q = (rr & 3) + 8 * (rr >> 2) + 4 * hh;
        const float ilq = __shfl(il, q);
        const size_t row = (size_t)b * SEQ + r + dil * (i0 + q);
#pragma unroll
        for (int db = 0; db < 2; ++db) ATT[row * MIX + h * 64 + db * 32 + qi] = (bf16)f2bf(o[db][rr] * ilq);
    }
}
__device__ __forceinline__ void dil_attn_sample_wg(int srow, const bf16* KVP, const float* buf1, const float* buf4, const float* buf16, bf16* A1, LAS float* scs, LAS f32x4* red, LAS float* msc, int wave) {
    const int lane = lane_id();
    const int b = srow >> 2, t = srow & 3, li = lane & 15, j = lane >> 4, l4 = lane * 4;
    const size_t row = (size_t)MP + srow;
    LAS float* sch = scs + j * SCP;
    const float c2 = 0.125f * 1.4426950408889634f;
#pragma unroll 1
    for (int g = 0; g < 3; ++g) {
        const int dil = g == 0 ? 1 : (g == 1 ? 4 : 16), Lb = g == 0 ? 128 : (g == 1 ? 512 : 2048);
        const float* buf = (g == 0 ? buf1 : (g == 1 ? buf4 : buf16)) + (size_t)b * Lb * 512;
        const float slope2 = __builtin_amdgcn_exp2f(-8.0f * (float)(4 * g + j + 1) / 12.0f) * (float)dil * 1.4426950408889634f;
        f32x4 q4 = bf4_to_f4(*(const v2u*)(KVP + row * KVW + 1536 + g * 256 + l4)); q4 = q4 * c2;
        const int mnew = g == 0 ? t + 1 : 1;
        const bf16* knew = KVP + ((size_t)MP + b * 4) * KVW + g * 256 + l4;
        if (wave == 0)
            for (int m = 0; m < mnew; ++m) {
                const f32x4 kk = bf4_to_f4(*(const v2u*)(knew + (size_t)(t - m * dil) * KVW));
                const float d = red16(q4.x * kk.x + q4.y * kk.y + q4.z * kk.z + q4.w * kk.w);
                if (li == 0) sch[m] = d - slope2 * (float)m;
            }
        {
            f32x4 kk[16];
#pragma unroll
            for (int i = 0; i < 16; ++i) { int m = mnew + wave + 8 * i; m = m <= 128 ? m : 128; kk[i] = *(const f32x4*)(buf + (size_t)(Lb + t - m * dil) * 512 + l4); }
#pragma unroll
            for (int i = 0; i < 16; ++i) { const int m = mnew + wave + 8 * i; const float d = red16(q4.x * kk[i].x + q4.y * kk[i].y + q4.z * kk[i].z + q4.w * kk[i].w);
                if (li == i && m <= 128) sch[m] = d - slope2 * (float)m; }
        }
        LDS_WAIT(); __syncthreads();
        float mx = -1e30f;
        for (int m = li; m <= 128; m += 16) mx = fmaxf(mx, sch[m]);
        mx = max16(mx);
        float sum = 0.f;
        for (int m = li; m <= 128; m += 16) sum += __builtin_amdgcn_exp2f(sch[m] - mx);
        sum = red16(sum);
        f32x4 o4 = {0.f, 0.f, 0.f, 0.f};
        if (wave == 0)
            for (int m = 0; m < mnew; ++m) o4 = o4 + bf4_to_f4(*(const v2u*)(knew + (size_t)(t - m * dil) * KVW + 768)) * __builtin_amdgcn_exp2f(sch[m] - mx);
        {
            f32x4 vv[16];
#pragma unroll
            for (int i = 0; i < 16; ++i) { int m = mnew + wave + 8 * i; m = m <= 128 ? m : 128; vv[i] = *(const f32x4*)(buf + (size_t)(Lb + t - m * dil) * 512 + 256 + l4); }
#pragma unroll
            for (int i = 0; i < 16; ++i) { const int m = mnew + wave + 8 * i; const float pw = m <= 128 ? __builtin_amdgcn_exp2f(sch[m <= 128 ? m : 128] - mx) : 0.f; o4 = o4 + vv[i] * pw; }
        }
        red[wave * 64 + lane] = o4;
        LDS_WAIT(); __syncthreads();
        if (wave == 0) {
            f32x4 o = red[lane];
#pragma unroll
            for (int w = 1; w < 8; ++w) o = o + red[w * 64 + lane];
            o = o * (1.f / sum);
            msc[(g * 5 + 0) * 64 + lane] = o.x; msc[(g * 5 + 1) * 64 + lane] = o.y; msc[(g * 5 + 2) * 64 + lane] = o.z; msc[(g * 5 + 3) * 64 + lane] = o.w;
            msc[(g * 5 + 4) * 64 + lane] = mx + __builtin_amdgcn_logf(sum);
        }
        LDS_WAIT(); __syncthreads();
    }
    if (wave == 0) {
        f32x4 og[3]; float lse[3];
#pragma unroll
        for (int g = 0; g < 3; ++g) { og[g] = (f32x4){msc[(g * 5 + 0) * 64 + lane], msc[(g * 5 + 1) * 64 + lane], msc[(g * 5 + 2) * 64 + lane], msc[(g * 5 + 3) * 64 + lane]}; lse[g] = msc[(g * 5 + 4) * 64 + lane]; }
        const float M = fmaxf(lse[0], fmaxf(lse[1], lse[2]));
        const float e0 = __builtin_amdgcn_exp2f(lse[0] - M), e1 = __builtin_amdgcn_exp2f(lse[1] - M), e2 = __builtin_amdgcn_exp2f(lse[2] - M);
        const float iden = 1.f / (e0 + e1 + e2);
        const float wg[3] = {e0 * iden, e1 * iden, e2 * iden};
#pragma unroll
        for (int g = 0; g < 3; ++g) {
            const f32x4 g4 = bf4_to_f4(*(const v2u*)(KVP + row * KVW + 2304 + g * 256 + l4));
            const f32x4 v = og[g] * wg[g];
            v2u w; w.x = pk2(v.x * fast_silu(g4.x), v.y * fast_silu(g4.y)); w.y = pk2(v.z * fast_silu(g4.z), v.w * fast_silu(g4.w));
            *(v2u*)(A1 + row * DM + g * 256 + l4) = w;
        }
    }
    LDS_WAIT(); __syncthreads();
}
__device__ __forceinline__ void dil_attn_phase(Frame& F, int flags, const float* const* in) {
    const bf16* KVP = (const bf16*)(F.ws + WS_KVP); bf16* ATT = (bf16*)(F.ws + WS_ATT); float* LSE = (float*)(F.ws + WS_LSE);
    LDS_WAIT(); __syncthreads();
    if (!(flags & 8))
    for (int srow = F.vcu; srow < MS; srow += F.G)
        dil_attn_sample_wg(srow, KVP, in[5], in[6], in[7], (bf16*)(F.ws + WS_A1), (LAS float*)(F.lds + RING_OFF), (LAS f32x4*)(F.lds + RING_OFF + 8192), (LAS float*)(F.lds + RING_OFF + 16384), F.wave);
    const int gw = F.vcu * NWAVES + F.wave, NGW = F.G * NWAVES;
    LAS unsigned char* wl = F.lds + RING_OFF + F.wave * 16384;
    constexpr int NT_P = BP * NH * (SEQ / 32);
    if (!(flags & 16))
    for (int tp = gw; tp < NT_P; tp += NGW) { const int x = tp % (SEQ / 32), bh = tp / (SEQ / 32), h = bh % NH, b = bh / NH; dil_attn_prompt_task(b, h, x, KVP, ATT, LSE, wl, 0); }
}
__device__ __forceinline__ void merge_gate_phase(Frame& F) {
    const bf16* KVP = (const bf16*)(F.ws + WS_KVP); const bf16* ATT = (const bf16*)(F.ws + WS_ATT); const float* LSE = (const float*)(F.ws + WS_LSE); bf16* A1 = (bf16*)(F.ws + WS_A1);
    const size_t gt = (size_t)F.vcu * NWAVES * 64 + TID_OF(F), nth = (size_t)F.G * NWAVES * 64;
    for (size_t i = gt; i < (size_t)MP * (MIX / 8); i += nth) {
        const size_t row = i / (MIX / 8); const int c = (int)(i % (MIX / 8)) * 8, h = c >> 6, j = h & 3;
        const float l0 = LSE[row * NH + j], l1 = LSE[row * NH + 4 + j], l2 = LSE[row * NH + 8 + j];
        const float mx = fmaxf(l0, fmaxf(l1, l2));
        const float den = __builtin_amdgcn_exp2f(l0 - mx) + __builtin_amdgcn_exp2f(l1 - mx) + __builtin_amdgcn_exp2f(l2 - mx);
        const float w = __builtin_amdgcn_exp2f(LSE[row * NH + h] - mx) / den;
        const v4u av = *(const v4u*)(ATT + row * MIX + c), gv = *(const v4u*)(KVP + row * KVW + 2304 + c);
        v4u o;
        o.x = pk2(pg8::bf_lo(av.x) * w * fast_silu(pg8::bf_lo(gv.x)), pg8::bf_hi(av.x) * w * fast_silu(pg8::bf_hi(gv.x)));
        o.y = pk2(pg8::bf_lo(av.y) * w * fast_silu(pg8::bf_lo(gv.y)), pg8::bf_hi(av.y) * w * fast_silu(pg8::bf_hi(gv.y)));
        o.z = pk2(pg8::bf_lo(av.z) * w * fast_silu(pg8::bf_lo(gv.z)), pg8::bf_hi(av.z) * w * fast_silu(pg8::bf_hi(gv.z)));
        o.w = pk2(pg8::bf_lo(av.w) * w * fast_silu(pg8::bf_lo(gv.w)), pg8::bf_hi(av.w) * w * fast_silu(pg8::bf_hi(gv.w)));
        *(v4u*)(A1 + row * DM + c) = o;
    }
}
#ifndef REP_LO
#define REP_LO 4
#define REP_HI 5
#endif
#ifndef REP_FLAGS
#define REP_FLAGS 6
#endif
struct Args { const float* in[25]; float* out; unsigned char* ws; int ph_lo, ph_hi, flags, pad; };
__global__ void __launch_bounds__(NWAVES * 64, 2) fwd(Args args) {
    extern __shared__ __attribute__((aligned(16))) unsigned char lds[];
    Frame F;
    F.lds = (LAS unsigned char*)lds;
    F.MISC = (volatile LAS unsigned*)(F.lds + MISC_OFF);
    F.wave = __builtin_amdgcn_readfirstlane((int)threadIdx.x >> 6);
    F.G = gridDim.x; { const int bx = blockIdx.x; F.vcu = (F.G % 8 == 0) ? (bx % 8) * (F.G / 8) + bx / 8 : bx; }
    F.ws = args.ws; F.out = args.out;
    F.ctl = (gu32*)(F.ws + WS_CTL);
    for (int u = TID_OF(F); u < (LDS_BYTES - LDSCTL_OFF) / 4; u += NWAVES * 64) ((LAS unsigned*)(F.lds + LDSCTL_OFF))[u] = 0u;
    __syncthreads();
    XcdBarrier bar = xcd_barrier_post((unsigned*)(F.ctl + CW_BAR), F.MISC + 8, F.wave);
    const int lo = args.ph_lo, hi = args.ph_hi;
#define IN(k) (lo <= (k) && (k) < hi)
#define BOTH(k) (IN(k) && IN((k) + 1))
    if (IN(0)) { p0_prologue(F, args.in);
        { const int tid_ = TID_OF(F);
          copy_cache<8>(args.in[5], F.out + O_D1S, 128, F.vcu, F.G, tid_); copy_cache<8>(args.in[6], F.out + O_D4S, 512, F.vcu, F.G, tid_); copy_cache<8>(args.in[7], F.out + O_D16S, 2048, F.vcu, F.G, tid_); }
 if (BOTH(0)) xcd_barrier(bar, F.wave); }
    if (IN(1)) {
        {
            pg8::Gemm g{(const bf16*)(F.ws + WS_XB), (const bf16*)(F.ws + WS_WIN0), 1024, 1024, 1024, 0, 0};
            pg8::StaticOrder S; S.init(MT, INW, F.G, (int)blockIdx.x);
            EpiProj0 E{(bf16*)(F.ws + WS_UGH), (bf16*)(F.ws + WS_US), (bf16*)(F.ws + WS_PROJR)};
            pg8::gemm_phase<EpiProj0, pg8::StaticOrder, true>(F.lds + RING_OFF, g, S, E, F.wave);
        }
        {
            pg8::Gemm g{(const bf16*)(F.ws + WS_MEMB), (const bf16*)(F.ws + WS_WMEM), 1024, 1024, 1024, 0, 0};
            pg8::StaticOrder S; S.init(BP * NMEM, 1024, F.G, (int)((blockIdx.x + 192u) % (unsigned)F.G));
            EpiMemKV E{F.out, (bf16*)(F.ws + WS_MKVB)};
            pg8::gemm_phase<EpiMemKV, pg8::StaticOrder, true>(F.lds + RING_OFF, g, S, E, F.wave);
        }
        if (BOTH(1)) xcd_barrier(bar, F.wave);
    }
    if (IN(2)) {
        pg8::Gemm g{(const bf16*)(F.ws + WS_UGH), (const bf16*)(F.ws + WS_PT), UGK, 256, 256, (size_t)1024 * UGK, (size_t)256 * 256};
        pg8::BatchOrder S; S.init(NG, 4, F.G, (int)blockIdx.x);
        EpiS E{(float*)(F.ws + WS_SST)};
        pg8::gemm_phase<EpiS, pg8::BatchOrder, true>(F.lds + RING_OFF, g, S, E, F.wave);
        if (BOTH(2)) xcd_barrier(bar, F.wave);
    }
    if (IN(3)) {
        pg8::Gemm g{(const bf16*)(F.ws + WS_UGH), (const bf16*)(F.ws + WS_TQ), UGK, UGK, UGK, (size_t)1024 * UGK, (size_t)256 * UGK};
        pg8::BatchOrder S; S.init(NG, 4, F.G, (int)blockIdx.x);
        { pg8::Unit u; for (int i = 0; S.next(i, u); ++i) s5_carry_scan(u, (const float*)(F.ws + WS_SST), (bf16*)(F.ws + WS_UGH), (const float*)(F.ws + WS_TAB), F.out, TID_OF(F)); }
        VM_WAIT(); __syncthreads();
        EpiY E{(bf16*)(F.ws + WS_Y)};
        pg8::gemm_phase<EpiY, pg8::BatchOrder, true>(F.lds + RING_OFF, g, S, E, F.wave);
        {
            const int lane = lane_id();
            const float* TAB = (const float*)(F.ws + WS_TAB);
            if ((int)blockIdx.x >= NG * 4) {
                const int nw = (F.G - NG * 4) * NWAVES;
                for (int task = ((int)blockIdx.x - NG * 4) * NWAVES + F.wave; task < 4096; task += nw)
                    s5_sample_task(task / NG, task % NG, args.in, TAB, (const bf16*)(F.ws + WS_US), (bf16*)(F.ws + WS_Y), F.out, lane);
            } else {
                for (int task = 4096 + (int)blockIdx.x * NWAVES + F.wave; task < BS * NG; task += NG * 4 * NWAVES)
                    s5_sample_task(task / NG, task % NG, args.in, TAB, (const bf16*)(F.ws + WS_US), (bf16*)(F.ws + WS_Y), F.out, lane);
            }
        }
        if (BOTH(3)) xcd_barrier(bar, F.wave);
    }
    if (IN(4)) {
        pg8::Gemm g{(const bf16*)(F.ws + WS_Y), (const bf16*)(F.ws + WS_WGLU), MIX, MIX, MIX, 0, 0};
        pg8::StaticOrder S; S.init(MT, MIX, F.G, (int)blockIdx.x);
        EpiGlu E{(const bf16*)(F.ws + WS_Y), (const bf16*)(F.ws + WS_PROJR), args.in[23], (bf16*)(F.ws + WS_A1)};
        if (!(args.flags & 1)) pg8::gemm_phase<EpiGlu, pg8::StaticOrder, true>(F.lds + RING_OFF, g, S, E, F.wave);
        mem_attn_phase(F, args.flags, 0, (const bf16*)(F.ws + WS_PROJR) + MIX, (const bf16*)(F.ws + WS_PROJR) + MIX + 256, PRW, args.in[2], (bf16*)(F.ws + WS_A1));
        if (BOTH(4)) xcd_barrier(bar, F.wave);
    }
    if (IN(5)) {
        pg8::Gemm g{(const bf16*)(F.ws + WS_A1), (const bf16*)(F.ws + WS_WOUT0), DM, DM, DM, 0, 0};
        pg8::StaticOrder S; S.init(MT, DM, F.G, (int)blockIdx.x);
        EpiR E{args.in[0], args.in[1], (float*)(F.ws + WS_R)};
        pg8::gemm_phase<EpiR, pg8::StaticOrder, true>(F.lds + RING_OFF, g, S, E, F.wave);
        if (BOTH(5)) xcd_barrier(bar, F.wave);
    }
    if (IN(6)) {
        ln_phase(F, (const float*)(F.ws + WS_R), args.in[11], args.in[12], (float*)(F.ws + WS_X1), (bf16*)(F.ws + WS_X1B));
        if (BOTH(6)) xcd_barrier(bar, F.wave);
    }
    if (IN(7)) {
        pg8::Gemm g{(const bf16*)(F.ws + WS_X1B), (const bf16*)(F.ws + WS_WB1), DM, DM, DM, 0, 0};
        pg8::StaticOrder S; S.init(MT, KVW, F.G, (int)blockIdx.x);
        EpiKVQ E{(bf16*)(F.ws + WS_KVP), F.out};
        pg8::gemm_phase<EpiKVQ, pg8::StaticOrder, true>(F.lds + RING_OFF, g, S, E, F.wave);
        if (BOTH(7)) xcd_barrier(bar, F.wave);
    }
    if (IN(8)) {
        dil_attn_phase(F, args.flags, args.in);
        mem_attn_phase(F, args.flags, 1, (const bf16*)(F.ws + WS_KVP) + 3072, (const bf16*)(F.ws + WS_KVP) + 3328, KVW, args.in[2], (bf16*)(F.ws + WS_A1));
        if (BOTH(8)) xcd_barrier(bar, F.wave);
    }
    if (IN(9)) { merge_gate_phase(F); if (BOTH(9)) xcd_barrier(bar, F.wave); }
    if (IN(10)) {
        pg8::Gemm g{(const bf16*)(F.ws + WS_A1), (const bf16*)(F.ws + WS_WOUT1), DM, DM, DM, 0, 0};
        pg8::StaticOrder S; S.init(MT, DM, F.G, (int)blockIdx.x);
        EpiR E{(const float*)(F.ws + WS_X1), (const float*)(F.ws + WS_X1) + (size_t)MP * DM, (float*)(F.ws + WS_R)};
        pg8::gemm_phase<EpiR, pg8::StaticOrder, true>(F.lds + RING_OFF, g, S, E, F.wave);
        if (BOTH(10)) xcd_barrier(bar, F.wave);
    }
    if (IN(11)) { ln_phase(F, (const float*)(F.ws + WS_R), args.in[11] + DM, args.in[12] + DM, F.out + O_Y, nullptr); }
#undef IN
#undef BOTH
}

__global__ void cvt_proj0(const bf16* UGH, const bf16* US, const bf16* PROJR, float* PROJ) {
    const size_t i = (size_t)blockIdx.x * blockDim.x + threadIdx.x;
    if (i >= (size_t)MT * INW) return;
    const int row = (int)(i / INW), col = (int)(i % INW);
    bf16 v;
    if (col < MIX) {
        if (row < MP) { const int b = row >> 11, t = row & 2047, g = col >> 4; v = UGH[(size_t)(g * 1024 + b * 128 + (t >> 4)) * UGK + (t & 15) * 16 + (col & 15)]; }
        else v = US[(size_t)(row - MP) * MIX + col];
    } else v = PROJR[(size_t)row * PRW + (col - MIX)];
    PROJ[i] = bf2f(v);
}

__global__ void cvt_bf16_f32(const bf16* src, float* dst, size_t n) {
    const size_t i = (size_t)blockIdx.x * blockDim.x + threadIdx.x;
    if (i < n) dst[i] = bf2f(src[i]);
}
__global__ void cvt_kvp(const bf16* KVP, float* KV, float* PROJ) {
    const size_t i = (size_t)blockIdx.x * blockDim.x + threadIdx.x;
    if (i >= (size_t)MT * KVW) return;
    const size_t row = i / KVW; const int col = (int)(i % KVW);
    const float v = bf2f(KVP[i]);
    if (col < 1536) KV[row * 1536 + col] = v; else PROJ[row * 2048 + (col - 1536)] = v;
}
extern "C" void kernel_launch(void* const* d_in, const int* in_sizes, int n_in, void* d_out, int out_size, void* d_ws, size_t ws_size, hipStream_t stream) {
    static int grid = 0;
    if (grid == 0) {
        int dev = 0, cus = 0, per_cu = 0;
        if (hipGetDevice(&dev) != hipSuccess || hipDeviceGetAttribute(&cus, hipDeviceAttributeMultiprocessorCount, dev) != hipSuccess) { fprintf(stderr, "kernel_launch: device query failed\n"); grid = -1; return; }
        if (hipFuncSetAttribute((const void*)fwd, hipFuncAttributeMaxDynamicSharedMemorySize, LDS_BYTES) != hipSuccess) { fprintf(stderr, "kernel_launch: hipFuncSetAttribute failed\n"); grid = -1; return; }
        if (hipOccupancyMaxActiveBlocksPerMultiprocessor(&per_cu, (const void*)fwd, NWAVES * 64, LDS_BYTES) != hipSuccess || per_cu < 1) { fprintf(stderr, "kernel_launch: occupancy query says %d\n", per_cu); per_cu = 1; }
        (void)hipGetLastError();
        grid = cus * 1;
        if (per_cu != 1) fprintf(stderr, "kernel_launch: note: occupancy query reports %d blocks/CU\n", per_cu);
    }
    if (grid < 0) return;
    hipMemsetAsync((char*)d_ws + WS_CTL, 0, CTL_ZERO_BYTES, stream);
    Args a{};
    for (int i = 0; i < 25; ++i) a.in[i] = (const float*)d_in[i];
    a.out = (float*)d_out; a.ws = (unsigned char*)d_ws; a.ph_lo = 0; a.ph_hi = 12;
    void* kargs[] = {&a};
    hipError_t e = hipLaunchCooperativeKernel((const void*)fwd, dim3(grid), dim3(NWAVES * 64), kargs, LDS_BYTES, stream);
    if (e != hipSuccess) fprintf(stderr, "kernel_launch: cooperative launch failed: %s\n", hipGetErrorString(e));
#if REP_HI > REP_LO
    hipMemsetAsync((char*)d_ws + WS_CTL, 0, CTL_ZERO_BYTES, stream);
    Args a2 = a; a2.ph_lo = REP_LO; a2.ph_hi = REP_HI; a2.flags = REP_FLAGS; void* kargs2[] = {&a2};
    hipLaunchCooperativeKernel((const void*)fwd, dim3(grid), dim3(NWAVES * 64), kargs2, LDS_BYTES, stream);
#endif

}
```

Measured before the change: 1.241 ms.

## Overlap cache window copies with GEMM phases via split workgroup roles

The sliding-window KV cache copy that ran in the prologue is broken into fixed pieces. Parts of it are handed to dedicated copy workgroups during the GEMM phases 1, 4, 5, 7 and 10, while the remaining workgroups do the GEMM. Sample memory attention is batched across TS rows per workgroup, and both attention phases split workgroups into sample and prompt roles. Default REP phase/flag macros change from a subrange to the full range. It also adds an unused in-GEMM copy path that is never instantiated with COPY=true. The aim is to hide copy bandwidth under compute, at the cost of fewer GEMM workgroups per phase.

```diff
diff --git a/kernel.hip b/kernel.hip
--- a/kernel.hip
+++ b/kernel.hip
@@ -39,8 +39,11 @@
 __device__ __forceinline__ float bf_lo(unsigned w) { return __uint_as_float(w << 16); }
 __device__ __forceinline__ float bf_hi(unsigned w) { return __uint_as_float(w & 0xffff0000u); }
 
-template <class Epi, class Sched, bool ALIGN_EPI>
-__device__ __forceinline__ void gemm_phase(PG8_LAS unsigned char* lds, const Gemm g, const Sched& S, const Epi& E, const int wid  ) {
+struct CopyCtx { const float* src; float* dst; int n, cnt; };
+constexpr int CP_LDS_OFF = 131072 + 1024;
+
+template <class Epi, class Sched, bool ALIGN_EPI, bool COPY>
+__device__ __forceinline__ void gemm_phase(PG8_LAS unsigned char* lds, const Gemm g, const Sched& S, const Epi& E, const int wid  , CopyCtx& cc) {
     int lane_ = (int)__builtin_amdgcn_mbcnt_hi(~0u, __builtin_amdgcn_mbcnt_lo(~0u, 0u)); asm volatile("" : "+v"(lane_));
     const int lane = lane_, tid = wid * 64 + lane, wr = wid >> 2, wc = wid & 3, fr = lane & 15, fq = lane >> 4;
     const int K = g.K, nt = K / BK;
@@ -85,6 +88,8 @@
     PG8_WAIT_V(2); PG8_BAR;
     PG8_STAGE(PG8_SB(1, 0), cB + kstep, voffB); PG8_STAGE(PG8_SA(1, 0), cA + kstep, voffA); PG8_STAGE(PG8_SB(1, 1), cB + hstepB + kstep, voffB);
     PG8_WAIT_V(6); PG8_BAR;
+    int cp_k = 0, cp_is = 0, cp_n0 = 0, cp_n1 = 0, cp_n2 = 0, cp_dn = 0; f32x4 cpv = {0.f, 0.f, 0.f, 0.f};
+    (void)cp_k; (void)cp_n0; (void)cp_n1; (void)cp_n2; (void)cp_dn; (void)cp_is; (void)cpv;
     for (;;) {
         const bool has_next = S.next(ui + 1, nxt);
         const char* nA = has_next ? PG8_APTR(nxt) : cA; const char* nB = has_next ? PG8_BPTR(nxt) : cB;
@@ -93,14 +98,28 @@
             const char* a1 = cA + (size_t)(t + 1) * kstep;
             const char* a2 = last ? nA : cA + (size_t)(t + 2) * kstep; const char* b2 = last ? nB : cB + (size_t)(t + 2) * kstep;
             const char* a3 = a2 + kstep; const char* b3 = b2 + kstep;
-            PG8_LDB(B0, 0, 0); PG8_LDB(B1, 0, 1); PG8_SCHED; PG8_LDA(At, 0, 0); PG8_STAGE(PG8_SA(1, 1), a1 + hstepA, voffA);
-            PG8_WAIT_V(8); PG8_WAIT_L(0); PG8_BAR; PG8_MMA(0, 0, At, B0); PG8_MMA(0, 1, At, B1); PG8_BAR; PG8_SCHED;
-            PG8_LDA(At, 0, 1); PG8_STAGE(PG8_SB(0, 0), b2, voffB); PG8_STAGE(PG8_SB(0, 1), b2 + hstepB, voffB); PG8_STAGE(PG8_SA(0, 0), a2, voffA);
-            PG8_WAIT_V(8); PG8_WAIT_L(0); PG8_BAR; PG8_MMA(1, 0, At, B0); PG8_MMA(1, 1, At, B1); PG8_BAR; PG8_SCHED;
-            PG8_LDB(B0, 1, 0); PG8_LDB(B1, 1, 1); PG8_SCHED; PG8_LDA(At, 1, 0); PG8_STAGE(PG8_SA(0, 1), a2 + hstepA, voffA);
-            PG8_WAIT_V(8); PG8_WAIT_L(0); PG8_BAR; PG8_MMA(0, 0, At, B0); PG8_MMA(0, 1, At, B1); PG8_BAR; PG8_SCHED;
-            PG8_LDA(At, 1, 1); PG8_STAGE(PG8_SB(1, 0), b3, voffB); PG8_STAGE(PG8_SB(1, 1), b3 + hstepB, voffB); PG8_STAGE(PG8_SA(1, 0), a3, voffA);
-            PG8_WAIT_V(8); PG8_WAIT_L(0); PG8_BAR; PG8_MMA(1, 0, At, B0); PG8_MMA(1, 1, At, B1); PG8_BAR; PG8_SCHED;
+#define PG8_FOUR_SP(W0, W1, W2, W3, CI, D0, D1, D2, D3, T0, T1, T2, T3) \
+            PG8_LDB(B0, 0, 0); PG8_LDB(B1, 0, 1); PG8_SCHED; PG8_LDA(At, 0, 0); PG8_STAGE(PG8_SA(1, 1), a1 + hstepA, voffA); CI; \
+            PG8_WAIT_V(W0); PG8_WAIT_L(0); PG8_BAR; D0; PG8_MMA(0, 0, At, B0); PG8_MMA(0, 1, At, B1); T0; PG8_BAR; PG8_SCHED; \
+            PG8_LDA(At, 0, 1); PG8_STAGE(PG8_SB(0, 0), b2, voffB); PG8_STAGE(PG8_SB(0, 1), b2 + hstepB, voffB); PG8_STAGE(PG8_SA(0, 0), a2, voffA); CI; \
+            PG8_WAIT_V(W1); PG8_WAIT_L(0); PG8_BAR; D1; PG8_MMA(1, 0, At, B0); PG8_MMA(1, 1, At, B1); T1; PG8_BAR; PG8_SCHED; \
+            PG8_LDB(B0, 1, 0); PG8_LDB(B1, 1, 1); PG8_SCHED; PG8_LDA(At, 1, 0); PG8_STAGE(PG8_SA(0, 1), a2 + hstepA, voffA); CI; \
+            PG8_WAIT_V(W2); PG8_WAIT_L(0); PG8_BAR; D2; PG8_MMA(0, 0, At, B0); PG8_MMA(0, 1, At, B1); T2; PG8_BAR; PG8_SCHED; \
+            PG8_LDA(At, 1, 1); PG8_STAGE(PG8_SB(1, 0), b3, voffB); PG8_STAGE(PG8_SB(1, 1), b3 + hstepB, voffB); PG8_STAGE(PG8_SA(1, 0), a3, voffA); CI; \
+            PG8_WAIT_V(W3); PG8_WAIT_L(0); PG8_BAR; D3; PG8_MMA(1, 0, At, B0); PG8_MMA(1, 1, At, B1); T3; PG8_BAR; PG8_SCHED;
+#define PG8_CP_ISSUE do { const int _n = cc.n < cc.cnt ? cc.n : (cc.n - cc.cnt < cc.cnt ? cc.n - cc.cnt : 0); ++cc.n; ++cp_k; \
+                __builtin_amdgcn_global_load_lds((const unsigned*)(cc.src + (size_t)_n * 2048 + tid * 4), (PG8_LAS unsigned*)(lds + CP_LDS_OFF + cp_is * 8192 + ldsw), 16, 0, 0); \
+                cp_n0 = cp_n1; cp_n1 = cp_n2; cp_n2 = _n; cp_is = cp_is == 2 ? 0 : cp_is + 1; } while (0)
+#define PG8_NOP do { } while (0)
+#define PG8_CP_DRAIN_LD do { if (cp_k > 2) { cpv = *(const PG8_LAS f32x4*)(lds + CP_LDS_OFF + cp_is * 8192 + ldsw + lane * 16); cp_dn = cp_n0; } } while (0)
+#define PG8_CP_DRAIN_ST do { asm volatile("" ::: "memory"); if (cp_k > 2) __builtin_nontemporal_store(cpv, (f32x4*)(cc.dst + (size_t)cp_dn * 2048 + tid * 4)); asm volatile("" ::: "memory"); } while (0)
+            if constexpr (COPY) { PG8_FOUR_SP(10, 10, 10, 10, PG8_CP_ISSUE, PG8_CP_DRAIN_LD, PG8_CP_DRAIN_LD, PG8_CP_DRAIN_LD, PG8_CP_DRAIN_LD, PG8_CP_DRAIN_ST, PG8_CP_DRAIN_ST, PG8_CP_DRAIN_ST, PG8_CP_DRAIN_ST) }
+            else { PG8_FOUR_SP(8, 8, 8, 8, PG8_NOP, PG8_NOP, PG8_NOP, PG8_NOP, PG8_NOP, PG8_NOP, PG8_NOP, PG8_NOP, PG8_NOP) }
+#undef PG8_FOUR_SP
+#undef PG8_CP_ISSUE
+#undef PG8_NOP
+#undef PG8_CP_DRAIN_LD
+#undef PG8_CP_DRAIN_ST
         }
         if constexpr (ALIGN_EPI) { if (wr == 0) PG8_BAR; }
         E(acc, cur, wr, wc, fr, fq);
@@ -119,6 +138,10 @@
     PG8_WAIT_V(0);
     if constexpr (!ALIGN_EPI) { if (wr == 0) PG8_BAR; }
     PG8_BAR;
+    if constexpr (COPY) { if (cp_k >= 2) {
+        const int s1 = cp_is == 2 ? 0 : cp_is + 1, s2 = s1 == 2 ? 0 : s1 + 1;
+        const f32x4 v1 = *(const PG8_LAS f32x4*)(lds + CP_LDS_OFF + s1 * 8192 + ldsw + lane * 16), v2 = *(const PG8_LAS f32x4*)(lds + CP_LDS_OFF + s2 * 8192 + ldsw + lane * 16);
+        __builtin_nontemporal_store(v1, (f32x4*)(cc.dst + (size_t)cp_n1 * 2048 + tid * 4)); __builtin_nontemporal_store(v2, (f32x4*)(cc.dst + (size_t)cp_n2 * 2048 + tid * 4)); } }
 #undef PG8_SA
 #undef PG8_SB
 #undef PG8_STAGE
@@ -262,6 +285,7 @@
     int vcu, G;
     unsigned char* ws;
     float* out;
+    pg8::CopyCtx cc;
 };
 __device__ __forceinline__ float wave_sum(float v) {
 #pragma unroll
@@ -386,6 +410,22 @@
 #pragma unroll
         for (int u = 0; u < UNR; ++u) { const long p = p0 + u; if (p < total) { const long b = p / ppb, r = (p % ppb) * 512 + tid;
             __builtin_nontemporal_store(v[u], (f32x4*)out + b * (long)win * 128 + r); } }
+    }
+}
+constexpr int CP_P1 = 128 * 31, CP_P4 = 128 * 127, CP_P16 = 128 * 511, CP_TOTAL = CP_P1 + CP_P4 + CP_P16;
+__device__ __forceinline__ void cp_piece_addr(const float* const* in, float* out, int p, const float*& src, float*& dst) {
+    if (p < CP_P16) { const int b = p / 511, r = p % 511; const size_t o = (size_t)b * 2048 * 512 + (size_t)r * 2048; src = in[7] + o + 2048; dst = out + O_D16S + o; }
+    else if (p < CP_P16 + CP_P4) { const int q = p - CP_P16, b = q / 127, r = q % 127; const size_t o = (size_t)b * 512 * 512 + (size_t)r * 2048; src = in[6] + o + 2048; dst = out + O_D4S + o; }
+    else { const int q = p - CP_P16 - CP_P4, b = q / 31, r = q % 31; const size_t o = (size_t)b * 128 * 512 + (size_t)r * 2048; src = in[5] + o + 2048; dst = out + O_D1S + o; }
+}
+template <int UNR>
+__device__ __forceinline__ void copy_pieces(const float* const* in, float* out, int p0, int p1, int w, int nw, int tid) {
+    for (int pb = p0 + w; pb < p1; pb += UNR * nw) {
+        f32x4 v[UNR];
+#pragma unroll
+        for (int u = 0; u < UNR; ++u) { const int p = pb + u * nw; if (p < p1) { const float* src; float* dst; cp_piece_addr(in, out, p, src, dst); v[u] = __builtin_nontemporal_load((const f32x4*)(src + tid * 4)); } }
+#pragma unroll
+        for (int u = 0; u < UNR; ++u) { const int p = pb + u * nw; if (p < p1) { const float* src; float* dst; cp_piece_addr(in, out, p, src, dst); __builtin_nontemporal_store(v[u], (f32x4*)(dst + tid * 4)); } }
     }
 }
 __device__ __forceinline__ void p0_prologue(Frame& F, const float* const* in) {
@@ -703,65 +743,90 @@
         }
     }
 }
-__device__ __forceinline__ void mem_attn_sample_wg(int srow, const bf16* qbase, const bf16* gbase, int qpitch, const float* cache_l  ,
+__device__ __forceinline__ void mem_attn_sample_wg(int b, const bf16* qbase, const bf16* gbase, int qpitch, const float* cache_l  ,
                                                    bf16* A1, LAS float* scs, LAS f32x4* red, int wave) {
     const int lane = lane_id();
-    const size_t row = (size_t)MP + srow;
-    const float* kvu = cache_l + (size_t)(srow / TS) * NMEM * 512 + (size_t)wave * 512;
-    const int l4 = lane * 4, li = lane & 15;
-    LAS float* sch = scs + (lane >> 4) * SCP;
+    const size_t row0 = (size_t)MP + b * TS;
+    const float* kvu = cache_l + (size_t)b * NMEM * 512 + (size_t)wave * 512;
+    const int l4 = lane * 4, li = lane & 15, hd = lane >> 4;
     const float c2 = 0.125f * 1.4426950408889634f;
-    f32x4 q4 = bf4_to_f4(*(const v2u*)(qbase + row * qpitch + l4)); q4 = q4 * c2;
+    f32x4 q4[TS];
+#pragma unroll
+    for (int t = 0; t < TS; ++t) { q4[t] = bf4_to_f4(*(const v2u*)(qbase + (row0 + t) * qpitch + l4)); q4[t] = q4[t] * c2; }
     {
         f32x4 kk[32];
 #pragma unroll
         for (int i = 0; i < 32; ++i) kk[i] = *(const f32x4*)(kvu + (size_t)i * 8 * 512 + l4);
 #pragma unroll
-        for (int i = 0; i < 32; ++i) { const float d = red16(q4.x * kk[i].x + q4.y * kk[i].y + q4.z * kk[i].z + q4.w * kk[i].w); if (li == (i & 15)) sch[wave + 8 * i] = d; }
+        for (int i = 0; i < 32; ++i)
+#pragma unroll
+            for (int t = 0; t < TS; ++t) { const float d = red16(q4[t].x * kk[i].x + q4[t].y * kk[i].y + q4[t].z * kk[i].z + q4[t].w * kk[i].w);
+                if (li == ((i * TS + t) & 15)) scs[(t * 4 + hd) * SCP + wave + 8 * i] = d; }
     }
     LDS_WAIT(); __syncthreads();
-    float mx = -1e30f;
-#pragma unroll
-    for (int i = 0; i < NMEM / 16; ++i) mx = fmaxf(mx, sch[li + 16 * i]);
-    mx = max16(mx);
-    float sum = 0.f;
-#pragma unroll
-    for (int i = 0; i < NMEM / 16; ++i) sum += __builtin_amdgcn_exp2f(sch[li + 16 * i] - mx);
-    sum = red16(sum);
-    f32x4 o4 = {0.f, 0.f, 0.f, 0.f};
+    float mx[TS], sum[TS];
+#pragma unroll
+    for (int t = 0; t < TS; ++t) {
+        const LAS float* sch = scs + (t * 4 + hd) * SCP;
+        float m_ = -1e30f;
+#pragma unroll
+        for (int i = 0; i < NMEM / 16; ++i) m_ = fmaxf(m_, sch[li + 16 * i]);
+        m_ = max16(m_);
+        float s_ = 0.f;
+#pragma unroll
+        for (int i = 0; i < NMEM / 16; ++i) s_ += __builtin_amdgcn_exp2f(sch[li + 16 * i] - m_);
+        mx[t] = m_; sum[t] = red16(s_);
+    }
+    f32x4 o4[TS];
+#pragma unroll
+    for (int t = 0; t < TS; ++t) o4[t] = (f32x4){0.f, 0.f, 0.f, 0.f};
     {
         f32x4 vv[32];
 #pragma unroll
         for (int i = 0; i < 32; ++i) vv[i] = *(const f32x4*)(kvu + (size_t)i * 8 * 512 + 256 + l4);
 #pragma unroll
-        for (int i = 0; i < 32; ++i) o4 = o4 + vv[i] * __builtin_amdgcn_exp2f(sch[wave + 8 * i] - mx);
-    }
-    red[wave * 64 + lane] = o4;
+        for (int i = 0; i < 32; ++i)
+#pragma unroll
+            for (int t = 0; t < TS; ++t) o4[t] = o4[t] + vv[i] * __builtin_amdgcn_exp2f(scs[(t * 4 + hd) * SCP + wave + 8 * i] - mx[t]);
+    }
+#pragma unroll
+    for (int t = 0; t < TS; ++t) red[(wave * TS + t) * 64 + lane] = o4[t];
     LDS_WAIT(); __syncthreads();
-    if (wave == 0) {
-        f32x4 o = red[lane];
-#pragma unroll
-        for (int w = 1; w < 8; ++w) o = o + red[w * 64 + lane];
-        const float inv = 1.f / sum;
+    if (wave < TS) {
+        f32x4 o = red[wave * 64 + lane];
+#pragma unroll
+        for (int w = 1; w < 8; ++w) o = o + red[(w * TS + wave) * 64 + lane];
+        float sm = sum[0];
+#pragma unroll
+        for (int t = 1; t < TS; ++t) sm = wave == t ? sum[t] : sm;
+        const float inv = 1.f / sm;
+        const size_t row = row0 + wave;
         const f32x4 g4 = bf4_to_f4(*(const v2u*)(gbase + row * qpitch + l4));
         v2u w2; w2.x = pk2(o.x * inv * fast_silu(g4.x), o.y * inv * fast_silu(g4.y)); w2.y = pk2(o.z * inv * fast_silu(g4.z), o.w * inv * fast_silu(g4.w));
         *(v2u*)(A1 + row * DM + MIX + l4) = w2;
     }
     LDS_WAIT(); __syncthreads();
 }
+constexpr int NSW = 128;
 __device__ __forceinline__ void mem_attn_phase(Frame& F, int flags, int layer, const bf16* qbase, const bf16* gbase, int qpitch, const float* cache_mem, bf16* A1) {
     LDS_WAIT(); __syncthreads();
-    if (!(flags & 2))
-    for (int srow = F.vcu; srow < MS; srow += F.G)
-        mem_attn_sample_wg(srow, qbase, gbase, qpitch, cache_mem + (size_t)layer * BS * NMEM * 512, A1, (LAS float*)(F.lds + RING_OFF), (LAS f32x4*)(F.lds + RING_OFF + 8192), F.wave);
-    const int gw = F.vcu * NWAVES + F.wave, NGW = F.G * NWAVES;
-    LAS unsigned char* wl = F.lds + RING_OFF + F.wave * 16384;
-    const bf16* mkvb = (const bf16*)(F.ws + WS_MKVB) + (size_t)layer * BP * NMEM * 512;
-    constexpr int NT_P = BP * 4 * (SEQ / 32);
-    if (!(flags & 4))
-    for (int tp = gw; tp < NT_P; tp += NGW) {
-        const int qblk = tp % (SEQ / 32), bh = tp / (SEQ / 32), h = bh & 3, b = bh >> 2;
-        mem_attn_prompt_task(b, h, qblk, qbase, gbase, qpitch, mkvb + (size_t)b * NMEM * 512, A1, wl, 0);
+    const bool two_roles = F.G > NSW;
+    if (!two_roles || F.vcu < NSW) {
+        if (!(flags & 2))
+        for (int b = F.vcu; b < BS; b += (two_roles ? NSW : F.G))
+            mem_attn_sample_wg(b, qbase, gbase, qpitch, cache_mem + (size_t)layer * BS * NMEM * 512, A1, (LAS float*)(F.lds + RING_OFF), (LAS f32x4*)(F.lds + RING_OFF + 20480), F.wave);
+    }
+    if (!two_roles || F.vcu >= NSW) {
+        const int nwg = two_roles ? F.G - NSW : F.G, wgi = two_roles ? F.vcu - NSW : F.vcu;
+        const int gw = wgi * NWAVES + F.wave, NGW = nwg * NWAVES;
+        LAS unsigned char* wl = F.lds + RING_OFF + F.wave * 16384;
+        const bf16* mkvb = (const bf16*)(F.ws + WS_MKVB) + (size_t)layer * BP * NMEM * 512;
+        constexpr int NT_P = BP * 4 * (SEQ / 32);
+        if (!(flags & 4))
+        for (int tp = gw; tp < NT_P; tp += NGW) {
+            const int qblk = tp % (SEQ / 32), bh = tp / (SEQ / 32), h = bh & 3, b = bh >> 2;
+            mem_attn_prompt_task(b, h, qblk, qbase, gbase, qpitch, mkvb + (size_t)b * NMEM * 512, A1, wl, 0);
+        }
     }
 }
 struct EpiR {
@@ -989,14 +1054,20 @@
 __device__ __forceinline__ void dil_attn_phase(Frame& F, int flags, const float* const* in) {
     const bf16* KVP = (const bf16*)(F.ws + WS_KVP); bf16* ATT = (bf16*)(F.ws + WS_ATT); float* LSE = (float*)(F.ws + WS_LSE);
     LDS_WAIT(); __syncthreads();
-    if (!(flags & 8))
-    for (int srow = F.vcu; srow < MS; srow += F.G)
-        dil_attn_sample_wg(srow, KVP, in[5], in[6], in[7], (bf16*)(F.ws + WS_A1), (LAS float*)(F.lds + RING_OFF), (LAS f32x4*)(F.lds + RING_OFF + 8192), (LAS float*)(F.lds + RING_OFF + 16384), F.wave);
-    const int gw = F.vcu * NWAVES + F.wave, NGW = F.G * NWAVES;
-    LAS unsigned char* wl = F.lds + RING_OFF + F.wave * 16384;
-    constexpr int NT_P = BP * NH * (SEQ / 32);
-    if (!(flags & 16))
-    for (int tp = gw; tp < NT_P; tp += NGW) { const int x = tp % (SEQ / 32), bh = tp / (SEQ / 32), h = bh % NH, b = bh / NH; dil_attn_prompt_task(b, h, x, KVP, ATT, LSE, wl, 0); }
+    const bool two_roles = F.G > NSW;
+    if (!two_roles || F.vcu < NSW) {
+        if (!(flags & 8))
+        for (int srow = F.vcu; srow < MS; srow += (two_roles ? NSW : F.G))
+            dil_attn_sample_wg(srow, KVP, in[5], in[6], in[7], (bf16*)(F.ws + WS_A1), (LAS float*)(F.lds + RING_OFF), (LAS f32x4*)(F.lds + RING_OFF + 8192), (LAS float*)(F.lds + RING_OFF + 16384), F.wave);
+    }
+    if (!two_roles || F.vcu >= NSW) {
+        const int nwg = two_roles ? F.G - NSW : F.G, wgi = two_roles ? F.vcu - NSW : F.vcu;
+        const int gw = wgi * NWAVES + F.wave, NGW = nwg * NWAVES;
+        LAS unsigned char* wl = F.lds + RING_OFF + F.wave * 16384;
+        constexpr int NT_P = BP * NH * (SEQ / 32);
+        if (!(flags & 16))
+        for (int tp = gw; tp < NT_P; tp += NGW) { const int x = tp % (SEQ / 32), bh = tp / (SEQ / 32), h = bh % NH, b = bh / NH; dil_attn_prompt_task(b, h, x, KVP, ATT, LSE, wl, 0); }
+    }
 }
 __device__ __forceinline__ void merge_gate_phase(Frame& F) {
     const bf16* KVP = (const bf16*)(F.ws + WS_KVP); const bf16* ATT = (const bf16*)(F.ws + WS_ATT); const float* LSE = (const float*)(F.ws + WS_LSE); bf16* A1 = (bf16*)(F.ws + WS_A1);
@@ -1017,11 +1088,11 @@
     }
 }
 #ifndef REP_LO
-#define REP_LO 4
-#define REP_HI 5
+#define REP_LO 0
+#define REP_HI 0
 #endif
 #ifndef REP_FLAGS
-#define REP_FLAGS 6
+#define REP_FLAGS 0
 #endif
 struct Args { const float* in[25]; float* out; unsigned char* ws; int ph_lo, ph_hi, flags, pad; };
 __global__ void __launch_bounds__(NWAVES * 64, 2) fwd(Args args) {
@@ -1033,6 +1104,16 @@
     F.G = gridDim.x; { const int bx = blockIdx.x; F.vcu = (F.G % 8 == 0) ? (bx % 8) * (F.G / 8) + bx / 8 : bx; }
     F.ws = args.ws; F.out = args.out;
     F.ctl = (gu32*)(F.ws + WS_CTL);
+    F.cc.src = nullptr; F.cc.dst = nullptr; F.cc.n = 0; F.cc.cnt = 0;
+    const int bslot = (int)blockIdx.x >> 3, bxcd = (int)blockIdx.x & 7; const bool split = (F.G == 256);
+    constexpr int NS1 = 24, NS4 = 25, NS5 = 24, NS7 = 29, NS10 = 24;
+    constexpr int CQ1 = 240, CQ4 = 100, CQ5 = 170, CQ7 = 330, CQ10 = 170;
+    constexpr int CB1 = 0, CB4 = CB1 + (32 - NS1) * 8 * CQ1, CB5 = CB4 + (32 - NS4) * 8 * CQ4, CB7 = CB5 + (32 - NS5) * 8 * CQ5, CB10 = CB7 + (32 - NS7) * 8 * CQ7, CBREST = CB10 + (32 - NS10) * 8 * CQ10;
+    static_assert(CBREST <= CP_TOTAL, "copy quotas exceed the piece space");
+#define ROLE_COMPUTE(NS) (!split || bslot < (NS))
+#define ROLE_G(NS) (split ? (NS) * 8 : F.G)
+#define ROLE_C(NS) (split ? bslot * 8 + bxcd : (int)blockIdx.x)
+#define ROLE_COPY(NS, CB, CQ) copy_pieces<8>(args.in, F.out, (CB), (CB) + (32 - (NS)) * 8 * (CQ), (bslot - (NS)) * 8 + bxcd, (32 - (NS)) * 8, TID_OF(F))
     for (int u = TID_OF(F); u < (LDS_BYTES - LDSCTL_OFF) / 4; u += NWAVES * 64) ((LAS unsigned*)(F.lds + LDSCTL_OFF))[u] = 0u;
     __syncthreads();
     XcdBarrier bar = xcd_barrier_post((unsigned*)(F.ctl + CW_BAR), F.MISC + 8, F.wave);
@@ -1040,21 +1121,24 @@
 #define IN(k) (lo <= (k) && (k) < hi)
 #define BOTH(k) (IN(k) && IN((k) + 1))
     if (IN(0)) { p0_prologue(F, args.in);
-        { const int tid_ = TID_OF(F);
-          copy_cache<8>(args.in[5], F.out + O_D1S, 128, F.vcu, F.G, tid_); copy_cache<8>(args.in[6], F.out + O_D4S, 512, F.vcu, F.G, tid_); copy_cache<8>(args.in[7], F.out + O_D16S, 2048, F.vcu, F.G, tid_); }
+        copy_pieces<8>(args.in, F.out, split ? CBREST : 0, CP_TOTAL, F.vcu, F.G, TID_OF(F));
+
+
  if (BOTH(0)) xcd_barrier(bar, F.wave); }
     if (IN(1)) {
         {
             pg8::Gemm g{(const bf16*)(F.ws + WS_XB), (const bf16*)(F.ws + WS_WIN0), 1024, 1024, 1024, 0, 0};
-            pg8::StaticOrder S; S.init(MT, INW, F.G, (int)blockIdx.x);
+            if (ROLE_COMPUTE(NS1)) {
+            pg8::StaticOrder S; S.init(MT, INW, ROLE_G(NS1), ROLE_C(NS1));
             EpiProj0 E{(bf16*)(F.ws + WS_UGH), (bf16*)(F.ws + WS_US), (bf16*)(F.ws + WS_PROJR)};
-            pg8::gemm_phase<EpiProj0, pg8::StaticOrder, true>(F.lds + RING_OFF, g, S, E, F.wave);
+            pg8::gemm_phase<EpiProj0, pg8::StaticOrder, true, false>(F.lds + RING_OFF, g, S, E, F.wave, F.cc);
+            } else ROLE_COPY(NS1, CB1, CQ1);
         }
         {
             pg8::Gemm g{(const bf16*)(F.ws + WS_MEMB), (const bf16*)(F.ws + WS_WMEM), 1024, 1024, 1024, 0, 0};
-            pg8::StaticOrder S; S.init(BP * NMEM, 1024, F.G, (int)((blockIdx.x + 192u) % (unsigned)F.G));
+            pg8::StaticOrder S; S.init(BP * NMEM, 1024, ROLE_G(NS1), ROLE_COMPUTE(NS1) ? (split ? (ROLE_C(NS1) + ROLE_G(NS1) - 144) % ROLE_G(NS1) : (int)((blockIdx.x + 192u) % (unsigned)F.G)) : 1 << 20);
             EpiMemKV E{F.out, (bf16*)(F.ws + WS_MKVB)};
-            pg8::gemm_phase<EpiMemKV, pg8::StaticOrder, true>(F.lds + RING_OFF, g, S, E, F.wave);
+            pg8::gemm_phase<EpiMemKV, pg8::StaticOrder, true, false>(F.lds + RING_OFF, g, S, E, F.wave, F.cc);
         }
         if (BOTH(1)) xcd_barrier(bar, F.wave);
     }
@@ -1062,7 +1146,7 @@
         pg8::Gemm g{(const bf16*)(F.ws + WS_UGH), (const bf16*)(F.ws + WS_PT), UGK, 256, 256, (size_t)1024 * UGK, (size_t)256 * 256};
         pg8::BatchOrder S; S.init(NG, 4, F.G, (int)blockIdx.x);
         EpiS E{(float*)(F.ws + WS_SST)};
-        pg8::gemm_phase<EpiS, pg8::BatchOrder, true>(F.lds + RING_OFF, g, S, E, F.wave);
+        pg8::gemm_phase<EpiS, pg8::BatchOrder, true, false>(F.lds + RING_OFF, g, S, E, F.wave, F.cc);
         if (BOTH(2)) xcd_barrier(bar, F.wave);
     }
     if (IN(3)) {
@@ -1071,7 +1155,7 @@
         { pg8::Unit u; for (int i = 0; S.next(i, u); ++i) s5_carry_scan(u, (const float*)(F.ws + WS_SST), (bf16*)(F.ws + WS_UGH), (const float*)(F.ws + WS_TAB), F.out, TID_OF(F)); }
         VM_WAIT(); __syncthreads();
         EpiY E{(bf16*)(F.ws + WS_Y)};
-        pg8::gemm_phase<EpiY, pg8::BatchOrder, true>(F.lds + RING_OFF, g, S, E, F.wave);
+        pg8::gemm_phase<EpiY, pg8::BatchOrder, true, false>(F.lds + RING_OFF, g, S, E, F.wave, F.cc);
         {
             const int lane = lane_id();
             const float* TAB = (const float*)(F.ws + WS_TAB);
@@ -1088,17 +1172,19 @@
     }
     if (IN(4)) {
         pg8::Gemm g{(const bf16*)(F.ws + WS_Y), (const bf16*)(F.ws + WS_WGLU), MIX, MIX, MIX, 0, 0};
-        pg8::StaticOrder S; S.init(MT, MIX, F.G, (int)blockIdx.x);
+        pg8::StaticOrder S; S.init(MT, MIX, ROLE_G(NS4), ROLE_COMPUTE(NS4) ? ROLE_C(NS4) : 1 << 20);
+        if (!ROLE_COMPUTE(NS4) && !(args.flags & 1)) ROLE_COPY(NS4, CB4, CQ4);
         EpiGlu E{(const bf16*)(F.ws + WS_Y), (const bf16*)(F.ws + WS_PROJR), args.in[23], (bf16*)(F.ws + WS_A1)};
-        if (!(args.flags & 1)) pg8::gemm_phase<EpiGlu, pg8::StaticOrder, true>(F.lds + RING_OFF, g, S, E, F.wave);
+        if (!(args.flags & 1)) pg8::gemm_phase<EpiGlu, pg8::StaticOrder, true, false>(F.lds + RING_OFF, g, S, E, F.wave, F.cc);
         mem_attn_phase(F, args.flags, 0, (const bf16*)(F.ws + WS_PROJR) + MIX, (const bf16*)(F.ws + WS_PROJR) + MIX + 256, PRW, args.in[2], (bf16*)(F.ws + WS_A1));
         if (BOTH(4)) xcd_barrier(bar, F.wave);
     }
     if (IN(5)) {
         pg8::Gemm g{(const bf16*)(F.ws + WS_A1), (const bf16*)(F.ws + WS_WOUT0), DM, DM, DM, 0, 0};
-        pg8::StaticOrder S; S.init(MT, DM, F.G, (int)blockIdx.x);
+        pg8::StaticOrder S; S.init(MT, DM, ROLE_G(NS5), ROLE_COMPUTE(NS5) ? ROLE_C(NS5) : 1 << 20);
+        if (!ROLE_COMPUTE(NS5)) ROLE_COPY(NS5, CB5, CQ5);
         EpiR E{args.in[0], args.in[1], (float*)(F.ws + WS_R)};
-        pg8::gemm_phase<EpiR, pg8::StaticOrder, true>(F.lds + RING_OFF, g, S, E, F.wave);
+        pg8::gemm_phase<EpiR, pg8::StaticOrder, true, false>(F.lds + RING_OFF, g, S, E, F.wave, F.cc);
         if (BOTH(5)) xcd_barrier(bar, F.wave);
     }
     if (IN(6)) {
@@ -1107,9 +1193,10 @@
     }
     if (IN(7)) {
         pg8::Gemm g{(const bf16*)(F.ws + WS_X1B), (const bf16*)(F.ws + WS_WB1), DM, DM, DM, 0, 0};
-        pg8::StaticOrder S; S.init(MT, KVW, F.G, (int)blockIdx.x);
+        pg8::StaticOrder S; S.init(MT, KVW, ROLE_G(NS7), ROLE_COMPUTE(NS7) ? ROLE_C(NS7) : 1 << 20);
+        if (!ROLE_COMPUTE(NS7)) ROLE_COPY(NS7, CB7, CQ7);
         EpiKVQ E{(bf16*)(F.ws + WS_KVP), F.out};
-        pg8::gemm_phase<EpiKVQ, pg8::StaticOrder, true>(F.lds + RING_OFF, g, S, E, F.wave);
+        pg8::gemm_phase<EpiKVQ, pg8::StaticOrder, true, false>(F.lds + RING_OFF, g, S, E, F.wave, F.cc);
         if (BOTH(7)) xcd_barrier(bar, F.wave);
     }
     if (IN(8)) {
@@ -1120,9 +1207,10 @@
     if (IN(9)) { merge_gate_phase(F); if (BOTH(9)) xcd_barrier(bar, F.wave); }
     if (IN(10)) {
         pg8::Gemm g{(const bf16*)(F.ws + WS_A1), (const bf16*)(F.ws + WS_WOUT1), DM, DM, DM, 0, 0};
-        pg8::StaticOrder S; S.init(MT, DM, F.G, (int)blockIdx.x);
+        pg8::StaticOrder S; S.init(MT, DM, ROLE_G(NS10), ROLE_COMPUTE(NS10) ? ROLE_C(NS10) : 1 << 20);
+        if (!ROLE_COMPUTE(NS10)) ROLE_COPY(NS10, CB10, CQ10);
         EpiR E{(const float*)(F.ws + WS_X1), (const float*)(F.ws + WS_X1) + (size_t)MP * DM, (float*)(F.ws + WS_R)};
-        pg8::gemm_phase<EpiR, pg8::StaticOrder, true>(F.lds + RING_OFF, g, S, E, F.wave);
+        pg8::gemm_phase<EpiR, pg8::StaticOrder, true, false>(F.lds + RING_OFF, g, S, E, F.wave, F.cc);
         if (BOTH(10)) xcd_barrier(bar, F.wave);
     }
     if (IN(11)) { ln_phase(F, (const float*)(F.ws + WS_R), args.in[11] + DM, args.in[12] + DM, F.out + O_Y, nullptr); }
```

New measurement: 1.129 ms. -9.0%, faster.
